# Kernel tuning notes

Hardware: AMD Instinct MI355X
Metric: run time of the kernel (lower is better)

The kernel has to match this reference:

```python
"""One inference step of a 2-layer YOCO-style hybrid decoder trunk serving a prompt group and a sample group with the same weights.

Layer pattern (DEPTH=2): layer 0 = S5 diagonal state-space mixer (mixer A); layer 1 = LongNet-style dilated sliding-window attention (mixer B) reading ONE shared K/V projected from the residual stream after the last A layer. Every layer also cross-attends (4 heads) into 256 memory tokens. Each layer: one combined input projection -> [mixer input | mixer SiLU gate | memory query | memory SiLU gate], one output projection over [gated mixer out | gated memory out], then DeepNorm post-LayerNorm x <- LN(alpha*x + out).

Inputs:
  x_prompt        (BATCH, SEQ, D_MODEL)
  x_sample        (DEC_BATCH, DEC_SEQ, D_MODEL)
  cache_mem_kv    (DEPTH, DEC_BATCH, N_MEM, 2, MEM_HEADS, HEAD_DIM)   per-layer memory keys/values
  state_ssm_re    (N_A_LAYERS, DEC_BATCH, SSM_GROUPS, SSM_STATE)      S5 state, real part
  state_ssm_im    (N_A_LAYERS, DEC_BATCH, SSM_GROUPS, SSM_STATE)      S5 state, imaginary part
  cache_dil1_kv   (DEC_BATCH, min(128, PAST_LEN), 2, HEADS_PER_GROUP, HEAD_DIM)   last rows of shared K/V, group (128,1)
  cache_dil4_kv   (DEC_BATCH, min(512, PAST_LEN), 2, HEADS_PER_GROUP, HEAD_DIM)   group (512,4)
  cache_dil16_kv  (DEC_BATCH, min(2048, PAST_LEN), 2, HEADS_PER_GROUP, HEAD_DIM)  group (2048,16)
  mem_prompt      (BATCH, N_MEM, D_MODEL)
  weights (see setup_inputs)
Returns the tuple:
  y_prompt        (BATCH, SEQ, D_MODEL)
  y_sample        (DEC_BATCH, DEC_SEQ, D_MODEL)
  mem_kv_prompt   (DEPTH, BATCH, N_MEM, 2, MEM_HEADS, HEAD_DIM)
  ssm_re_prompt, ssm_im_prompt   (N_A_LAYERS, BATCH, SSM_GROUPS, SSM_STATE)
  dil1_kv_prompt  (BATCH, min(128, SEQ), 2, HEADS_PER_GROUP, HEAD_DIM)
  dil4_kv_prompt  (BATCH, min(512, SEQ), 2, HEADS_PER_GROUP, HEAD_DIM)
  dil16_kv_prompt (BATCH, min(2048, SEQ), 2, HEADS_PER_GROUP, HEAD_DIM)
  ssm_re_sample, ssm_im_sample   (N_A_LAYERS, DEC_BATCH, SSM_GROUPS, SSM_STATE)
  dil1_kv_sample  (DEC_BATCH, min(128, PAST_LEN + DEC_SEQ), 2, HEADS_PER_GROUP, HEAD_DIM)
  dil4_kv_sample  (DEC_BATCH, min(512, PAST_LEN + DEC_SEQ), 2, HEADS_PER_GROUP, HEAD_DIM)
  dil16_kv_sample (DEC_BATCH, min(2048, PAST_LEN + DEC_SEQ), 2, HEADS_PER_GROUP, HEAD_DIM)
"""
import math
import jax, jax.numpy as jnp
from jax import lax

D_MODEL = 1024
BATCH = 8
SEQ = 2048
DEPTH = 2
DEC_BATCH = 128
DEC_SEQ = 4
PAST_LEN = 2048

N_A_LAYERS = DEPTH // 2
HEAD_DIM = 64
MIX_WIDTH = 3 * D_MODEL // 4
MEM_WIDTH = D_MODEL - MIX_WIDTH
MEM_HEADS = MEM_WIDTH // HEAD_DIM
N_MEM = 256
SSM_GROUP = 16
SSM_GROUPS = MIX_WIDTH // SSM_GROUP
SSM_STATE = 64
DIL_GROUPS = ((128, 1), (512, 4), (2048, 16))
N_DIL = len(DIL_GROUPS)
ATT_HEADS = MIX_WIDTH // HEAD_DIM
HEADS_PER_GROUP = ATT_HEADS // N_DIL
IN_SPLITS = (MIX_WIDTH, 2 * MIX_WIDTH, 2 * MIX_WIDTH + MEM_WIDTH)
IN_WIDTH = 2 * MIX_WIDTH + 2 * MEM_WIDTH
OUT_WIDTH = MIX_WIDTH + MEM_WIDTH
DEEPNORM_ALPHA = (2.0 * DEPTH) ** 0.25
DEEPNORM_BETA = (8.0 * DEPTH) ** -0.25
LN_EPS = 1e-5
SCALE = HEAD_DIM ** -0.5
NEG_INF = -1e30
DT_MIN, DT_MAX = 1e-3, 1e-1


def layer_norm(x, g, b):
    xf = x.astype(jnp.float32)
    mu = jnp.mean(xf, axis=-1, keepdims=True)
    var = jnp.mean(jnp.square(xf - mu), axis=-1, keepdims=True)
    return ((xf - mu) * lax.rsqrt(var + LN_EPS) * g + b).astype(x.dtype)


def alibi_slopes():
    return 2.0 ** (-8.0 * jnp.arange(1, ATT_HEADS + 1, dtype=jnp.float32) / ATT_HEADS)


def _linear_combine(left, right):
    a_l, b_l = left
    a_r, b_r = right
    return a_l * a_r, a_r * b_l + b_r


def s5_branch(u, h0_re, h0_im, lam_re, lam_im, log_dt, b_re, b_im, c_re, c_im, d_skip, w_glu, b_glu):
    """u: (B,T,MIX_WIDTH); h0: (B,G,P). Returns y (B,T,MIX_WIDTH) and final state (re, im)."""
    f32 = jnp.float32
    Bn, T, _ = u.shape
    lam = lax.complex(jnp.minimum(lam_re.astype(f32), -1e-4), lam_im.astype(f32))
    dt = jnp.exp(log_dt.astype(f32))[:, None]
    lam_bar = jnp.exp(lam * dt)
    b_bar = ((lam_bar - 1.0) / lam)[:, :, None] * lax.complex(b_re.astype(f32), b_im.astype(f32))
    c = lax.complex(c_re.astype(f32), c_im.astype(f32))
    h0 = lax.complex(h0_re.astype(f32), h0_im.astype(f32))
    ug = u.astype(f32).reshape(Bn, T, SSM_GROUPS, SSM_GROUP)
    bu = jnp.einsum('btgc,gpc->btgp', ug.astype(jnp.complex64), b_bar)
    bu = bu.at[:, 0].add(lam_bar * h0)
    a = jnp.broadcast_to(lam_bar, bu.shape)
    _, h = lax.associative_scan(_linear_combine, (a, bu), axis=1)
    y = jnp.real(jnp.einsum('btgp,gcp->btgc', h, c)) + d_skip.astype(f32) * ug
    y = jax.nn.gelu(y.reshape(Bn, T, MIX_WIDTH))
    y = y * jax.nn.sigmoid(y @ w_glu.astype(f32) + b_glu.astype(f32))
    h_last = h[:, -1]
    return y, (jnp.real(h_last), jnp.imag(h_last))


def mem_attention(q, mem_k, mem_v):
    """q: (B,T,MEM_WIDTH); mem_k/mem_v: (B,N_MEM,MEM_HEADS,HEAD_DIM)."""
    Bn, T, _ = q.shape
    q = q.reshape(Bn, T, MEM_HEADS, HEAD_DIM)
    s = jnp.einsum('bthe,bmhe->bhtm', q, mem_k).astype(jnp.float32) * SCALE
    p = jax.nn.softmax(s, axis=-1)
    o = jnp.einsum('bhtm,bmhe->bthe', p.astype(mem_v.dtype), mem_v)
    return o.reshape(Bn, T, MEM_WIDTH)


def _dilated_group_full(q, k, v, slopes, window, dil):
    """Causal dilated window attention over a full sequence. q,k,v: (B,S,H,E).
    Position t reads t - m*dil for m = 0..window/dil. Positions are split by residue mod dil;
    inside each residue stream the pattern is a band of window/dil+1 keys, evaluated in
    blocks of n queries against (previous block, current block)."""
    f32 = jnp.float32
    Bn, S, H, E = q.shape
    n = window // dil
    L = S // dil
    nblk = -(-L // n)
    Lp = nblk * n

    def strided(t, front):
        t = t.reshape(Bn, L, dil, H, E).transpose(0, 2, 1, 3, 4)
        return jnp.pad(t, ((0, 0), (0, 0), (front, Lp - L), (0, 0), (0, 0)))

    def banded(t):
        t = strided(t, n).reshape(Bn, dil, nblk + 1, n, H, E)
        return jnp.concatenate([t[:, :, :-1], t[:, :, 1:]], axis=3)

    qb = strided(q, 0).reshape(Bn, dil, nblk, n, H, E)
    kb, vb = banded(k), banded(v)
    i = jnp.arange(n)[:, None]
    u = jnp.arange(2 * n)[None, :]
    delta = i + n - u
    key_pos = (jnp.arange(nblk)[:, None, None] - 1) * n + u
    valid = (delta >= 0) & (delta <= n) & (key_pos >= 0)
    bias = -slopes.astype(f32)[:, None, None] * (delta * dil).astype(f32)
    s = jnp.einsum('brjihe,brjuhe->brjhiu', qb, kb).astype(f32) * SCALE + bias
    s = jnp.where(valid[:, None], s, NEG_INF)
    lse = jax.nn.logsumexp(s, axis=-1)
    p = jnp.exp(s - lse[..., None])
    o = jnp.einsum('brjhiu,brjuhe->brjihe', p.astype(vb.dtype), vb)
    o = o.reshape(Bn, dil, Lp, H, E)[:, :, :L].transpose(0, 2, 1, 3, 4).reshape(Bn, S, H, E)
    lse = lse.transpose(0, 1, 2, 4, 3).reshape(Bn, dil, Lp, H)[:, :, :L]
    lse = lse.transpose(0, 2, 1, 3).reshape(Bn, S, H)
    return o, lse


def _dilated_group_cached(q, k_new, v_new, buf_k, buf_v, slopes, window, dil):
    """Same attention for new tokens reading a window buffer. q,k_new,v_new: (B,T,H,E);
    buf_k/buf_v: (B,Lb,H,E) holding positions P-Lb..P-1."""
    f32 = jnp.float32
    T = q.shape[1]
    Lb = buf_k.shape[1]
    n = window // dil
    kc = jnp.concatenate([buf_k, k_new], axis=1)
    vc = jnp.concatenate([buf_v, v_new], axis=1)
    dist = jnp.arange(n + 1) * dil
    idx = Lb + jnp.arange(T)[:, None] - dist[None, :]
    valid = idx >= 0
    idx = jnp.maximum(idx, 0)
    kg = kc[:, idx]
    vg = vc[:, idx]
    bias = -slopes.astype(f32)[:, None, None] * dist.astype(f32)
    s = jnp.einsum('bthe,btmhe->bhtm', q, kg).astype(f32) * SCALE + bias
    s = jnp.where(valid, s, NEG_INF)
    lse = jax.nn.logsumexp(s, axis=-1)
    p = jnp.exp(s - lse[..., None])
    o = jnp.einsum('bhtm,btmhe->bthe', p.astype(vg.dtype), vg)
    return o, lse.transpose(0, 2, 1)


def _merge_groups(outs, lses):
    w = jax.nn.softmax(jnp.stack(lses, axis=0), axis=0)
    o = jnp.concatenate([outs[g].astype(jnp.float32) * w[g][..., None] for g in range(N_DIL)], axis=2)
    Bn, T = o.shape[0], o.shape[1]
    return o.reshape(Bn, T, MIX_WIDTH)


def dilated_attention_prompt(q, kv):
    slopes = alibi_slopes()
    outs, lses = [], []
    for g, (win, dil) in enumerate(DIL_GROUPS):
        hs = slice(g * HEADS_PER_GROUP, (g + 1) * HEADS_PER_GROUP)
        o, lse = _dilated_group_full(q[:, :, hs], kv[:, :, 0, hs], kv[:, :, 1, hs], slopes[hs], win, dil)
        outs.append(o)
        lses.append(lse)
    return _merge_groups(outs, lses)


def dilated_attention_sample(q, kv, buffers):
    slopes = alibi_slopes()
    outs, lses = [], []
    for g, (win, dil) in enumerate(DIL_GROUPS):
        hs = slice(g * HEADS_PER_GROUP, (g + 1) * HEADS_PER_GROUP)
        buf = buffers[g]
        o, lse = _dilated_group_cached(q[:, :, hs], kv[:, :, 0, hs], kv[:, :, 1, hs],
                                       buf[:, :, 0], buf[:, :, 1], slopes[hs], win, dil)
        outs.append(o)
        lses.append(lse)
    return _merge_groups(outs, lses)


def mixer_layer(x, mem_k, mem_v, branch, w_in, w_out, ln_g, ln_b):
    proj = x @ w_in
    u, gate, mq, mgate = jnp.split(proj, IN_SPLITS, axis=-1)
    y, aux = branch(u)
    y = y.astype(x.dtype) * jax.nn.silu(gate)
    m = mem_attention(mq, mem_k, mem_v).astype(x.dtype) * jax.nn.silu(mgate)
    out = jnp.concatenate([y, m], axis=-1) @ w_out
    return layer_norm(DEEPNORM_ALPHA * x + out, ln_g, ln_b), aux


def run_trunk(x, mem_kv, h0_re, h0_im, attn_fn, w_in, w_out, ln_g, ln_b, ssm_lambda_re, ssm_lambda_im,
              ssm_log_dt, ssm_b_re, ssm_b_im, ssm_c_re, ssm_c_im, ssm_d, w_glu, b_glu, w_kv_shared):
    h_re, h_im = [], []
    kv = None
    for l in range(DEPTH):
        mem_k, mem_v = mem_kv[l][:, :, 0], mem_kv[l][:, :, 1]
        if l < N_A_LAYERS:
            def branch(u, l=l):
                return s5_branch(u, h0_re[l], h0_im[l], ssm_lambda_re[l], ssm_lambda_im[l], ssm_log_dt[l],
                                 ssm_b_re[l], ssm_b_im[l], ssm_c_re[l], ssm_c_im[l], ssm_d[l], w_glu[l], b_glu[l])
            x, (hr, hi) = mixer_layer(x, mem_k, mem_v, branch, w_in[l], w_out[l], ln_g[l], ln_b[l])
            h_re.append(hr)
            h_im.append(hi)
            if l == N_A_LAYERS - 1:
                Bn, T, _ = x.shape
                kv = (x @ w_kv_shared).reshape(Bn, T, 2, ATT_HEADS, HEAD_DIM)
        else:
            def branch(u, kv=kv):
                Bn, T, _ = u.shape
                return attn_fn(u.reshape(Bn, T, ATT_HEADS, HEAD_DIM), kv), None
            x, _ = mixer_layer(x, mem_k, mem_v, branch, w_in[l], w_out[l], ln_g[l], ln_b[l])
    return x, jnp.stack(h_re, axis=0), jnp.stack(h_im, axis=0), kv


def setup_inputs(seed: int = 0) -> dict:
    key = jax.random.key(seed)
    ks = jax.random.split(key, 28)
    f32 = jnp.float32

    def nrm(k, shape, scale=1.0):
        return jax.random.normal(k, shape, f32) * scale

    win_lens = [min(w, PAST_LEN) for (w, _) in DIL_GROUPS]
    n_idx = jnp.arange(SSM_STATE, dtype=f32)
    return {
        "x_prompt": nrm(ks[0], (BATCH, SEQ, D_MODEL)),
        "x_sample": nrm(ks[1], (DEC_BATCH, DEC_SEQ, D_MODEL)),
        "cache_mem_kv": nrm(ks[2], (DEPTH, DEC_BATCH, N_MEM, 2, MEM_HEADS, HEAD_DIM)),
        "state_ssm_re": nrm(ks[3], (N_A_LAYERS, DEC_BATCH, SSM_GROUPS, SSM_STATE), 0.3),
        "state_ssm_im": nrm(ks[4], (N_A_LAYERS, DEC_BATCH, SSM_GROUPS, SSM_STATE), 0.3),
        "cache_dil1_kv": nrm(ks[5], (DEC_BATCH, win_lens[0], 2, HEADS_PER_GROUP, HEAD_DIM)),
        "cache_dil4_kv": nrm(ks[6], (DEC_BATCH, win_lens[1], 2, HEADS_PER_GROUP, HEAD_DIM)),
        "cache_dil16_kv": nrm(ks[7], (DEC_BATCH, win_lens[2], 2, HEADS_PER_GROUP, HEAD_DIM)),
        "mem_prompt": nrm(ks[8], (BATCH, N_MEM, D_MODEL)),
        "w_in": nrm(ks[9], (DEPTH, D_MODEL, IN_WIDTH), D_MODEL ** -0.5),
        "w_out": nrm(ks[10], (DEPTH, OUT_WIDTH, D_MODEL), OUT_WIDTH ** -0.5 * DEEPNORM_BETA),
        "ln_g": 1.0 + nrm(ks[11], (DEPTH, D_MODEL), 0.01),
        "ln_b": nrm(ks[12], (DEPTH, D_MODEL), 0.01),
        "w_mem_kv": jnp.concatenate([nrm(ks[13], (DEPTH, D_MODEL, MEM_WIDTH), D_MODEL ** -0.5),
                                     nrm(ks[14], (DEPTH, D_MODEL, MEM_WIDTH), D_MODEL ** -0.5 * DEEPNORM_BETA)], axis=-1),
        "ssm_lambda_re": -0.5 + nrm(ks[15], (N_A_LAYERS, SSM_GROUPS, SSM_STATE), 0.01),
        "ssm_lambda_im": math.pi * n_idx + nrm(ks[16], (N_A_LAYERS, SSM_GROUPS, SSM_STATE), 0.01),
        "ssm_log_dt": jax.random.uniform(ks[17], (N_A_LAYERS, SSM_GROUPS), f32, math.log(DT_MIN), math.log(DT_MAX)),
        "ssm_b_re": nrm(ks[18], (N_A_LAYERS, SSM_GROUPS, SSM_STATE, SSM_GROUP), (2 * SSM_GROUP) ** -0.5),
        "ssm_b_im": nrm(ks[19], (N_A_LAYERS, SSM_GROUPS, SSM_STATE, SSM_GROUP), (2 * SSM_GROUP) ** -0.5),
        "ssm_c_re": nrm(ks[20], (N_A_LAYERS, SSM_GROUPS, SSM_GROUP, SSM_STATE), 0.5),
        "ssm_c_im": nrm(ks[21], (N_A_LAYERS, SSM_GROUPS, SSM_GROUP, SSM_STATE), 0.5),
        "ssm_d": nrm(ks[22], (N_A_LAYERS, SSM_GROUPS, SSM_GROUP)),
        "w_glu": nrm(ks[23], (N_A_LAYERS, MIX_WIDTH, MIX_WIDTH), MIX_WIDTH ** -0.5),
        "b_glu": nrm(ks[24], (N_A_LAYERS, MIX_WIDTH), 0.01),
        "w_kv_shared": jnp.concatenate([nrm(ks[25], (D_MODEL, MIX_WIDTH), D_MODEL ** -0.5),
                                        nrm(ks[26], (D_MODEL, MIX_WIDTH), D_MODEL ** -0.5 * DEEPNORM_BETA)], axis=-1),
    }


def reference(x_prompt, x_sample, cache_mem_kv, state_ssm_re, state_ssm_im, cache_dil1_kv, cache_dil4_kv,
              cache_dil16_kv, mem_prompt, w_in, w_out, ln_g, ln_b, w_mem_kv, ssm_lambda_re, ssm_lambda_im,
              ssm_log_dt, ssm_b_re, ssm_b_im, ssm_c_re, ssm_c_im, ssm_d, w_glu, b_glu, w_kv_shared):
    weights = (w_in, w_out, ln_g, ln_b, ssm_lambda_re, ssm_lambda_im, ssm_log_dt, ssm_b_re, ssm_b_im,
               ssm_c_re, ssm_c_im, ssm_d, w_glu, b_glu, w_kv_shared)

    Bp = x_prompt.shape[0]
    mem_kv_prompt = jnp.einsum('bmd,ldk->lbmk', mem_prompt, w_mem_kv).reshape(
        DEPTH, Bp, N_MEM, 2, MEM_HEADS, HEAD_DIM)
    zeros = jnp.zeros((N_A_LAYERS, Bp, SSM_GROUPS, SSM_STATE), jnp.float32)
    y_prompt, ssm_re_prompt, ssm_im_prompt, kv_p = run_trunk(
        x_prompt, mem_kv_prompt, zeros, zeros, dilated_attention_prompt, *weights)
    S = kv_p.shape[1]
    win_p = [kv_p[:, S - min(win, S):, :, g * HEADS_PER_GROUP:(g + 1) * HEADS_PER_GROUP]
             for g, (win, _) in enumerate(DIL_GROUPS)]
    dil1_kv_prompt, dil4_kv_prompt, dil16_kv_prompt = win_p

    buffers = (cache_dil1_kv, cache_dil4_kv, cache_dil16_kv)

    def attn_sample(q, kv):
        return dilated_attention_sample(q, kv, buffers)

    y_sample, ssm_re_sample, ssm_im_sample, kv_s = run_trunk(
        x_sample, cache_mem_kv, state_ssm_re, state_ssm_im, attn_sample, *weights)
    win_s = []
    for g, (win, _) in enumerate(DIL_GROUPS):
        full = jnp.concatenate([buffers[g], kv_s[:, :, :, g * HEADS_PER_GROUP:(g + 1) * HEADS_PER_GROUP]], axis=1)
        keep = min(win, full.shape[1])
        win_s.append(full[:, full.shape[1] - keep:])
    dil1_kv_sample, dil4_kv_sample, dil16_kv_sample = win_s

    return (y_prompt, y_sample, mem_kv_prompt, ssm_re_prompt, ssm_im_prompt, dil1_kv_prompt, dil4_kv_prompt,
            dil16_kv_prompt, ssm_re_sample, ssm_im_sample, dil1_kv_sample, dil4_kv_sample, dil16_kv_sample)
```

## Files before the change

### kernel.hip

```cpp
#include <hip/hip_runtime.h>
#include <cstdio>
#include <cstdint>
#include <math.h>
namespace pg8 {
#define PG8_LAS __attribute__((address_space(3)))
typedef unsigned short bf16_t;
typedef short bf16x8 __attribute__((ext_vector_type(8)));
typedef float f32x4 __attribute__((ext_vector_type(4)));
typedef float f32x2 __attribute__((ext_vector_type(2)));
typedef unsigned u32x4 __attribute__((ext_vector_type(4)));
typedef unsigned u32x2 __attribute__((ext_vector_type(2)));
constexpr int BM = 256, BK = 64, HALF = 128, HTB = HALF * BK * 2, STAGE_BYTES = 8 * HTB, NXCD = 8, WGM = 8;

__host__ __device__ __forceinline__ int lds_byte(int r, int c) { const int st = (r >> 4) * 2 + (c >> 5), rr = r & 15, cc = c & 31, ob = rr * 64 + cc * 2; return st * 1024 + (ob ^ (((ob >> 9) & 1) << 5)); }
__host__ __device__ __forceinline__ void stage_rc(int b, int& R, int& C) { const int st = b / 1024, sb = b % 1024, swz = sb ^ (((sb >> 9) & 1) << 5); R = (st >> 1) * 16 + swz / 64; C = (st & 1) * 32 + (swz % 64) / 2; }
__host__ __device__ __forceinline__ int perm32(int rho) { const int n = rho >> 4, i = rho & 15; return 8 * (i >> 2) + 4 * n + (i & 3); }

struct Unit { int pm, pn, gb; };
struct Gemm { const bf16_t* A; const bf16_t* Bt; int lda, ldb, K; size_t bsA, bsB; };

struct StaticOrder {
    int nM, nN, nwg, G, c;
    __device__ void init(int M, int N, int G_, int c_) { nM = M / BM; nN = N / BM; nwg = nM * nN; G = G_; c = c_; }
    __device__ bool next(int i, Unit& u) const {
        const long L = (long)i * G + c; if (L >= nwg) return false;
        int wgid = (int)L; { const int q = nwg / NXCD, r = nwg % NXCD, xcd = wgid % NXCD, off = wgid / NXCD; wgid = (xcd < r ? xcd * (q + 1) : r * (q + 1) + (xcd - r) * q) + off; }
        const int nig = WGM * nN, gid = wgid / nig, fm = gid * WGM, gsz = (nM - fm) < WGM ? (nM - fm) : WGM;
        u.pm = fm + ((wgid % nig) % gsz); u.pn = (wgid % nig) / gsz; u.gb = 0; return true;
    }
};
struct BatchOrder {
    int nM, nwg, G, c;
    __device__ void init(int nB, int nM_, int G_, int c_) { nM = nM_; nwg = nB * nM_; G = G_; c = c_; }
    __device__ bool next(int i, Unit& u) const { const long L = (long)i * G + c; if (L >= nwg) return false; u.gb = (int)L / nM; u.pm = (int)L % nM; u.pn = 0; return true; }
};

__device__ __forceinline__ unsigned cvt_pk_bf16(float lo, float hi) { unsigned r; asm volatile("v_cvt_pk_bf16_f32 %0, %1, %2" : "=v"(r) : "v"(lo), "v"(hi)); return r; }
__device__ __forceinline__ float bf_lo(unsigned w) { return __uint_as_float(w << 16); }
__device__ __forceinline__ float bf_hi(unsigned w) { return __uint_as_float(w & 0xffff0000u); }

template <class Epi, class Sched, bool ALIGN_EPI>
__device__ __forceinline__ void gemm_phase(PG8_LAS unsigned char* lds, const Gemm g, const Sched& S, const Epi& E) {
    const int tid = threadIdx.x, wid = __builtin_amdgcn_readfirstlane(tid >> 6), lane = tid & 63, wr = wid >> 2, wc = wid & 3, fr = lane & 15, fq = lane >> 4;
    const int K = g.K, nt = K / BK;
    unsigned voffA[2], voffB[2];
#pragma unroll
    for (int i = 0; i < 2; ++i) { int R, C; stage_rc(tid * 16 + i * 8192, R, C); const int Rb = Epi::PERM ? ((R & ~31) + perm32(R & 31)) : R;
        voffA[i] = (unsigned)(R * g.lda + C) * 2u; voffB[i] = (unsigned)(Rb * g.ldb + C) * 2u; }
    const size_t kstep = (size_t)(BK * 2);
    const size_t hstepA = (size_t)HALF * g.lda * 2, hstepB = (size_t)HALF * g.ldb * 2;
    const size_t tstepA = 2 * hstepA, tstepB = 2 * hstepB;
    const unsigned ldsw = (unsigned)wid * 1024u;
    const int aoff = lds_byte(wr * 64 + fr, fq * 8), boff = lds_byte(wc * 32 + fr, fq * 8);
#define PG8_SA(b, h) (((b) * 2 + (h)) * HTB)
#define PG8_SB(b, h) ((4 + (b) * 2 + (h)) * HTB)
#define PG8_STAGE(bufoff, gbase, voff) do { _Pragma("unroll") for (int _i = 0; _i < 2; ++_i) \
        __builtin_amdgcn_global_load_lds((const unsigned*)((const char*)(gbase) + (voff)[_i]), (PG8_LAS unsigned*)(lds + (bufoff) + ldsw + _i * 8192), 16, 0, 0); } while (0)
#define PG8_LDA(dst, b, h) do { _Pragma("unroll") for (int m = 0; m < 4; ++m) _Pragma("unroll") for (int k = 0; k < 2; ++k) dst[m][k] = *(const PG8_LAS bf16x8*)(lds + PG8_SA(b, h) + aoff + m * 2048 + k * 1024); } while (0)
#define PG8_LDB(dst, b, h) do { _Pragma("unroll") for (int n = 0; n < 2; ++n) _Pragma("unroll") for (int k = 0; k < 2; ++k) dst[n][k] = *(const PG8_LAS bf16x8*)(lds + PG8_SB(b, h) + boff + n * 2048 + k * 1024); } while (0)
#define PG8_MMA(ai, bj, At, Bt) do { __builtin_amdgcn_s_setprio(1); _Pragma("unroll") for (int m = 0; m < 4; ++m) _Pragma("unroll") for (int n = 0; n < 2; ++n) _Pragma("unroll") for (int k = 0; k < 2; ++k) \
        acc[ai][bj][m][n] = __builtin_amdgcn_mfma_f32_16x16x32_bf16(Bt[n][k], At[m][k], acc[ai][bj][m][n], 0, 0, 0); __builtin_amdgcn_s_setprio(0); } while (0)
#define PG8_WAIT_V(n) asm volatile("s_waitcnt vmcnt(" #n ")" ::: "memory")
#define PG8_WAIT_L(n) asm volatile("s_waitcnt lgkmcnt(" #n ")" ::: "memory")
#define PG8_BAR __builtin_amdgcn_s_barrier()
#define PG8_SCHED __builtin_amdgcn_sched_barrier(0)
#define PG8_APTR(u) ((const char*)g.A + ((size_t)(u).gb * g.bsA) * 2 + (size_t)(u).pm * tstepA)
#define PG8_BPTR(u) ((const char*)g.Bt + ((size_t)(u).gb * g.bsB) * 2 + (size_t)(u).pn * tstepB)
    Unit cur, nxt; int ui = 0;
    if (!S.next(0, cur)) return;
    f32x4 acc[2][2][4][2];
#pragma unroll
    for (int a = 0; a < 2; ++a)
#pragma unroll
        for (int b = 0; b < 2; ++b)
#pragma unroll
            for (int m = 0; m < 4; ++m)
#pragma unroll
                for (int n = 0; n < 2; ++n) acc[a][b][m][n] = (f32x4){0.f, 0.f, 0.f, 0.f};
    bf16x8 At[4][2], B0[2][2], B1[2][2];
    const char* cA = PG8_APTR(cur); const char* cB = PG8_BPTR(cur);
    PG8_STAGE(PG8_SB(0, 0), cB, voffB); PG8_STAGE(PG8_SB(0, 1), cB + hstepB, voffB); PG8_STAGE(PG8_SA(0, 0), cA, voffA); PG8_STAGE(PG8_SA(0, 1), cA + hstepA, voffA);
    if (wr == 1) PG8_BAR;
    PG8_WAIT_V(2); PG8_BAR;
    PG8_STAGE(PG8_SB(1, 0), cB + kstep, voffB); PG8_STAGE(PG8_SA(1, 0), cA + kstep, voffA); PG8_STAGE(PG8_SB(1, 1), cB + hstepB + kstep, voffB);
    PG8_WAIT_V(6); PG8_BAR;
    for (;;) {
        const bool has_next = S.next(ui + 1, nxt);
        const char* nA = has_next ? PG8_APTR(nxt) : cA; const char* nB = has_next ? PG8_BPTR(nxt) : cB;
        for (int t = 0; t < nt; t += 2) {
            const bool last = (t == nt - 2);
            const char* a1 = cA + (size_t)(t + 1) * kstep;
            const char* a2 = last ? nA : cA + (size_t)(t + 2) * kstep; const char* b2 = last ? nB : cB + (size_t)(t + 2) * kstep;
            const char* a3 = a2 + kstep; const char* b3 = b2 + kstep;
            PG8_LDB(B0, 0, 0); PG8_LDB(B1, 0, 1); PG8_SCHED; PG8_LDA(At, 0, 0); PG8_STAGE(PG8_SA(1, 1), a1 + hstepA, voffA);
            PG8_WAIT_V(8); PG8_WAIT_L(0); PG8_BAR; PG8_MMA(0, 0, At, B0); PG8_MMA(0, 1, At, B1); PG8_BAR; PG8_SCHED;
            PG8_LDA(At, 0, 1); PG8_STAGE(PG8_SB(0, 0), b2, voffB); PG8_STAGE(PG8_SB(0, 1), b2 + hstepB, voffB); PG8_STAGE(PG8_SA(0, 0), a2, voffA);
            PG8_WAIT_V(8); PG8_WAIT_L(0); PG8_BAR; PG8_MMA(1, 0, At, B0); PG8_MMA(1, 1, At, B1); PG8_BAR; PG8_SCHED;
            PG8_LDB(B0, 1, 0); PG8_LDB(B1, 1, 1); PG8_SCHED; PG8_LDA(At, 1, 0); PG8_STAGE(PG8_SA(0, 1), a2 + hstepA, voffA);
            PG8_WAIT_V(8); PG8_WAIT_L(0); PG8_BAR; PG8_MMA(0, 0, At, B0); PG8_MMA(0, 1, At, B1); PG8_BAR; PG8_SCHED;
            PG8_LDA(At, 1, 1); PG8_STAGE(PG8_SB(1, 0), b3, voffB); PG8_STAGE(PG8_SB(1, 1), b3 + hstepB, voffB); PG8_STAGE(PG8_SA(1, 0), a3, voffA);
            PG8_WAIT_V(8); PG8_WAIT_L(0); PG8_BAR; PG8_MMA(1, 0, At, B0); PG8_MMA(1, 1, At, B1); PG8_BAR; PG8_SCHED;
        }
        if constexpr (ALIGN_EPI) { if (wr == 0) PG8_BAR; }
        E(acc, cur, wr, wc, fr, fq);
        if (!has_next) break;
#pragma unroll
        for (int a = 0; a < 2; ++a)
#pragma unroll
            for (int b = 0; b < 2; ++b)
#pragma unroll
                for (int m = 0; m < 4; ++m)
#pragma unroll
                    for (int n = 0; n < 2; ++n) acc[a][b][m][n] = (f32x4){0.f, 0.f, 0.f, 0.f};
        cur = nxt; cA = nA; cB = nB; ++ui;
        if constexpr (ALIGN_EPI) { if (wr == 1) PG8_BAR; }
    }
    PG8_WAIT_V(0);
    if constexpr (!ALIGN_EPI) { if (wr == 0) PG8_BAR; }
    PG8_BAR;
#undef PG8_SA
#undef PG8_SB
#undef PG8_STAGE
#undef PG8_LDA
#undef PG8_LDB
#undef PG8_MMA
#undef PG8_WAIT_V
#undef PG8_WAIT_L
#undef PG8_BAR
#undef PG8_SCHED
#undef PG8_APTR
#undef PG8_BPTR
}
}
constexpr int NWAVES = 8;
constexpr int DM = 1024, BP = 8, SEQ = 2048, BS = 128, TS = 4;
constexpr int MP = BP * SEQ, MS = BS * TS, MT = MP + MS;
constexpr int INW = 2048, MIX = 768, NMEM = 256, NG = 48, NP = 64, NC = 16, NH = 12;
constexpr int PRW = 1280;
constexpr int KVW = 3584;
constexpr int UGK = 384;
constexpr float ALPHA = 1.41421356237309515f, LN_EPS = 1e-5f;
constexpr size_t O_Y = 0, O_MEMKV = 17301504, O_SRE_P = 19398656, O_SIM_P = 19423232, O_D1P = 19447808, O_D4P = 19972096,
                 O_D16P = 22069248, O_SRE_S = 30457856, O_SIM_S = 30851072, O_D1S = 31244288, O_D4S = 39632896, O_D16S = 73187328;
constexpr size_t MiB = 1u << 20;
constexpr size_t WS_CTL = 0, CTL_ZERO_BYTES = 1 * MiB;
constexpr size_t WS_WIN0 = 1 * MiB;
constexpr size_t WS_WB1 = 5 * MiB;
constexpr size_t WS_WOUT0 = 12 * MiB;
constexpr size_t WS_WOUT1 = 14 * MiB;
constexpr size_t WS_WGLU = 16 * MiB;
constexpr size_t WS_WMEM = 18 * MiB;
constexpr size_t WS_MEMB = 20 * MiB;
constexpr size_t WS_PT = 24 * MiB;
constexpr size_t WS_TQ = 30 * MiB;
constexpr size_t WS_TAB = 39 * MiB;
constexpr size_t WS_MKVB = 40 * MiB;
constexpr size_t WS_XB = 44 * MiB;
constexpr size_t WS_UGH = 78 * MiB;
constexpr size_t WS_US = 114 * MiB;
constexpr size_t WS_PROJR = 115 * MiB;
constexpr size_t WS_SST = 157 * MiB;
constexpr size_t WS_Y = 181 * MiB;
constexpr size_t WS_A1 = 206 * MiB;
constexpr size_t WS_R = 240 * MiB;
constexpr size_t WS_X1 = 307 * MiB;
constexpr size_t WS_X1B = 374 * MiB;
constexpr size_t WS_KVP = 408 * MiB;
constexpr size_t WS_ATT = 524 * MiB;
constexpr size_t WS_LSE = 549 * MiB;
constexpr size_t WS_END = 551 * MiB;
constexpr int TB_L16R = 0, TB_L16I = 3072, TB_LBR = 6144, TB_LBI = 9216, TB_BBR = 12288, TB_BBI = 12288 + 49152;
constexpr int CW_BAR = 4096;

constexpr int RING_OFF = 0, RING_BYTES = 131072;
constexpr int LDSCTL_OFF = RING_BYTES, MISC_OFF = LDSCTL_OFF + 320;
constexpr int LDS_BYTES = 147456;

#define GAS __attribute__((address_space(1)))
#define LAS __attribute__((address_space(3)))
typedef unsigned short bf16;
typedef unsigned v4u __attribute__((ext_vector_type(4)));
typedef unsigned v2u __attribute__((ext_vector_type(2)));
typedef float f32x4 __attribute__((ext_vector_type(4)));
typedef short bf16x8 __attribute__((ext_vector_type(8)));
typedef GAS unsigned gu32;
#define RLX_AGENT __ATOMIC_RELAXED, __HIP_MEMORY_SCOPE_AGENT
#define LDS_WAIT() asm volatile("s_waitcnt lgkmcnt(0)" ::: "memory")
#define VM_WAIT() asm volatile("s_waitcnt vmcnt(0)" ::: "memory")
__device__ __forceinline__ unsigned f2bf(float f) { unsigned u = __builtin_bit_cast(unsigned, f); return (u + 0x7fffu + ((u >> 16) & 1u)) >> 16; }
__device__ __forceinline__ unsigned pk2(float lo, float hi) { return f2bf(lo) | (f2bf(hi) << 16); }
__device__ __forceinline__ float bf2f(unsigned short h) { return __uint_as_float((unsigned)h << 16); }

#define XB_TMO      128
#define XB_XCNT(j)  (256  + 64 * (j))
#define XB_XSUB(j)  (1280 + 64 * (j))
#define XB_XGEN(j)  (2304 + 64 * (j))
#define XB_TOP      3328
#define XB_TOPGEN   3392
#define XCD_BAR_WORDS 3456
#define XB_SPIN_CAP (1u << 18)
__device__ __forceinline__ unsigned xb_ld(unsigned* p)              { return __hip_atomic_load(p, __ATOMIC_RELAXED, __HIP_MEMORY_SCOPE_AGENT); }
__device__ __forceinline__ unsigned xb_add(unsigned* p, unsigned v) { return __hip_atomic_fetch_add(p, v, __ATOMIC_RELAXED, __HIP_MEMORY_SCOPE_AGENT); }
__device__ __forceinline__ unsigned xb_xcc_id() { return (unsigned)__builtin_amdgcn_s_getreg((3 << 11) | 20) & 0xFu; }
#define XB_SPIN(cond, bar) do { unsigned _sp = 0; while (cond) { __builtin_amdgcn_s_sleep(1); \
    if ((++_sp & 255u) == 0u) { if (xb_ld(&(bar)[XB_TMO])) break; if (_sp > XB_SPIN_CAP) { atomicAdd(&(bar)[XB_TMO], 1u); break; } } } } while (0)
struct XcdBarrier { unsigned* bar; unsigned x; volatile LAS unsigned* st; };
__device__ __forceinline__ XcdBarrier xcd_barrier_post(unsigned* bar, volatile LAS unsigned* st) {
    XcdBarrier b; b.bar = bar; b.x = xb_xcc_id(); b.st = st;
    if (threadIdx.x == 0) (void)xb_add(&bar[XB_XCNT(b.x)], 1u);
    return b;
}
__device__ __forceinline__ void xcd_barrier_complete(unsigned* bar, unsigned x, unsigned& nloc, unsigned& nx) {
    const unsigned G = gridDim.x * gridDim.y * gridDim.z;
    unsigned sum, cnt, mine, sp = 0u;
    for (;;) {
        sum = 0u; cnt = 0u; mine = 0u;
#pragma unroll
        for (unsigned j = 0; j < 16; ++j) { const unsigned c = xb_ld(&bar[XB_XCNT(j)]); sum += c; cnt += (c > 0u) ? 1u : 0u; mine = (j == x) ? c : mine; }
        if (sum == G) break;
        __builtin_amdgcn_s_sleep(1);
        if ((++sp & 255u) == 0u) { if (xb_ld(&bar[XB_TMO])) break; if (sp > XB_SPIN_CAP) { atomicAdd(&bar[XB_TMO], 1u); break; } }
    }
    nloc = mine > 0u ? mine : 1u; nx = cnt > 0u ? cnt : 1u;
}
__device__ __forceinline__ void xcd_barrier(const XcdBarrier& b) {
    asm volatile("s_waitcnt vmcnt(0)" ::: "memory");
    __syncthreads();
    if (threadIdx.x == 0) {
        unsigned* bar = b.bar;
        __builtin_amdgcn_s_waitcnt(0);
        unsigned nloc = b.st[0], nx = b.st[1];
        if (nloc == 0u) { xcd_barrier_complete(bar, b.x, nloc, nx); b.st[0] = nloc; b.st[1] = nx; }
        const unsigned old = xb_add(&bar[XB_XSUB(b.x)], 1u);
        const unsigned gen = old / nloc;
        if (old + 1u == (gen + 1u) * nloc) {
            __builtin_amdgcn_fence(__ATOMIC_RELEASE, "agent");
            asm volatile("s_waitcnt vmcnt(0)" ::: "memory");
            const unsigned og = xb_add(&bar[XB_TOP], 1u);
            const unsigned tg = og / nx;
            if (og + 1u == (tg + 1u) * nx) xb_add(&bar[XB_TOPGEN], 1u);
            else XB_SPIN(xb_ld(&bar[XB_TOPGEN]) == tg, bar);
            __builtin_amdgcn_fence(__ATOMIC_ACQUIRE, "agent");
            xb_add(&bar[XB_XGEN(b.x)], 1u);
            asm volatile("s_waitcnt vmcnt(0)" ::: "memory");
        } else {
            XB_SPIN(xb_ld(&bar[XB_XGEN(b.x)]) == gen, bar);
            __builtin_amdgcn_fence(__ATOMIC_ACQUIRE, "agent");
            asm volatile("s_waitcnt vmcnt(0)" ::: "memory");
        }
    }
    __syncthreads();
}

struct Frame {
    LAS unsigned char* lds;
    volatile LAS unsigned* MISC;
    gu32* ctl;
    int tid, lane, wave;
    int vcu, G;
    unsigned char* ws;
    float* out;
};
__device__ __forceinline__ float wave_sum(float v) {
#pragma unroll
    for (int o = 1; o < 64; o <<= 1) v += __shfl_xor(v, o);
    return v;
}
__device__ __forceinline__ float wave_max(float v) {
#pragma unroll
    for (int o = 1; o < 64; o <<= 1) v = fmaxf(v, __shfl_xor(v, o));
    return v;
}
__device__ __forceinline__ int opaque_i(int x) { asm volatile("" : "+v"(x)); return x; }
__device__ __forceinline__ void p0_transpose_item(const float* W, int K, int N, bf16* WT, int row_off, LAS float* scr, int item, int lane) {
    const int nblk = N / 32, kb = item / nblk, nb = item % nblk, k0 = 64 * kb, n0 = 32 * nb;
#pragma unroll 8
    for (int i = 0; i < 32; ++i) { const int kk = 2 * i + (lane >> 5); scr[kk * 33 + (lane & 31)] = W[(size_t)(k0 + kk) * N + n0 + (lane & 31)]; }
    LDS_WAIT(); asm volatile("" ::: "memory");
    const int c = lane & 7;
#pragma unroll
    for (int j = 0; j < 4; ++j) { const int n = (lane >> 3) + 8 * j; const LAS float* s = scr + (8 * c) * 33 + n;
        v4u o; o.x = pk2(s[0 * 33], s[1 * 33]); o.y = pk2(s[2 * 33], s[3 * 33]); o.z = pk2(s[4 * 33], s[5 * 33]); o.w = pk2(s[6 * 33], s[7 * 33]);
        *(GAS v4u*)(WT + (size_t)(row_off + n0 + n) * K + k0 + 8 * c) = o; }
    LDS_WAIT(); asm volatile("" ::: "memory");
}
__device__ __forceinline__ void row_to_bf16(const float* xrow, bf16* orow, int lane) {
    const GAS f32x4* xr = (const GAS f32x4*)xrow + lane;
    GAS unsigned long long* o8 = (GAS unsigned long long*)orow + lane;
#pragma unroll
    for (int j = 0; j < 4; ++j) { const f32x4 v = xr[64 * j]; o8[64 * j] = (unsigned long long)pk2(v.x, v.y) | ((unsigned long long)pk2(v.z, v.w) << 32); }
}
__device__ __forceinline__ void s5_tables_group(int g, const float* lam_re, const float* lam_im, const float* log_dt, const float* b_re, const float* b_im,
                                                const float* c_re, const float* c_im, const float* dsk, bf16* PT, bf16* TQ, float* TAB, LAS float* L, int tid) {
    LAS float* pwr = L;
    LAS float* pwi = L + 1088;
    LAS float* cre = L + 2176;
    LAS float* cim = L + 3200;
    LAS float* bbr = L + 4224;
    LAS float* bbi = L + 5248;
    LAS float* dk = L + 6272;
    LAS float* Kd = L + 6288;
    {
        const int p = tid & 63, dd = tid >> 6, gp = g * 64 + p;
        const double lr = fmin((double)lam_re[gp], -1e-4), li = (double)lam_im[gp], dt = exp((double)log_dt[g]);
        for (int d = dd; d <= 16; d += 8) {
            const double mag = exp((double)d * lr * dt), ang = (double)d * li * dt;
            pwr[d * 64 + p] = (float)(mag * cos(ang)); pwi[d * 64 + p] = (float)(mag * sin(ang));
            if (d == 16) { TAB[TB_L16R + gp] = (float)(mag * cos(ang)); TAB[TB_L16I + gp] = (float)(mag * sin(ang)); }
            if (d == 1) { TAB[TB_LBR + gp] = (float)(mag * cos(ang)); TAB[TB_LBI + gp] = (float)(mag * sin(ang)); }
        }
        if (dd == 0) {
            const double mag = exp(lr * dt), ang = li * dt, zr = mag * cos(ang), zi = mag * sin(ang);
            const double a = zr - 1.0, b = zi, den = lr * lr + li * li;
            const double cr = (a * lr + b * li) / den, ci = (b * lr - a * li) / den;
            for (int c = 0; c < 16; ++c) {
                const double br = b_re[gp * 16 + c], bi = b_im[gp * 16 + c];
                const float vr = (float)(cr * br - ci * bi), vi = (float)(cr * bi + ci * br);
                bbr[p * 16 + c] = vr; bbi[p * 16 + c] = vi;
                TAB[TB_BBR + gp * 16 + c] = vr; TAB[TB_BBI + gp * 16 + c] = vi;
            }
        }
        for (int i = tid; i < 1024; i += 512) { cre[i] = c_re[g * 1024 + i]; cim[i] = c_im[g * 1024 + i]; }
        if (tid < 16) dk[tid] = dsk[g * 16 + tid];
    }
    __syncthreads();
    for (int r = 0; r < 8; ++r) {
        const int idx = tid + 512 * r, d = idx >> 8, c = (idx >> 4) & 15, c2 = idx & 15;
        float s = 0.f;
        for (int p = 0; p < 64; ++p) {
            const float zr = cre[c * 64 + p] * pwr[d * 64 + p] - cim[c * 64 + p] * pwi[d * 64 + p];
            const float zi = cre[c * 64 + p] * pwi[d * 64 + p] + cim[c * 64 + p] * pwr[d * 64 + p];
            s += zr * bbr[p * 16 + c2] - zi * bbi[p * 16 + c2];
        }
        Kd[idx] = s;
    }
    __syncthreads();
    bf16* tq = TQ + (size_t)g * 256 * 384;
    for (int q = tid; q < 256 * 48; q += 512) {
        const int row = q / 48, kc = (q % 48) * 8, j = row >> 4, c = row & 15;
        float v[8];
        if (kc < 256) {
            const int i = kc >> 4, c0 = kc & 15;
#pragma unroll
            for (int e = 0; e < 8; ++e) { float x = 0.f; if (i <= j) { x = Kd[((j - i) << 8) + (c << 4) + c0 + e]; if (i == j && c == c0 + e) x += dk[c]; } v[e] = x; }
        } else {
            const int n0 = kc - 256;
#pragma unroll
            for (int e = 0; e < 8; ++e) { const int n = n0 + e, p = n & 63;
                const float zr = cre[c * 64 + p] * pwr[(j + 1) * 64 + p] - cim[c * 64 + p] * pwi[(j + 1) * 64 + p];
                const float zi = cre[c * 64 + p] * pwi[(j + 1) * 64 + p] + cim[c * 64 + p] * pwr[(j + 1) * 64 + p];
                v[e] = n < 64 ? zr : -zi; }
        }
        v4u o; o.x = pk2(v[0], v[1]); o.y = pk2(v[2], v[3]); o.z = pk2(v[4], v[5]); o.w = pk2(v[6], v[7]);
        *(GAS v4u*)(tq + (size_t)row * 384 + kc) = o;
    }
    bf16* pt = PT + (size_t)g * 256 * 256;
    for (int q = tid; q < 256 * 32; q += 512) {
        const int n = q >> 5, kc = (q & 31) * 8, i = kc >> 4, c0 = kc & 15, p = n & 63;
        float v[8];
#pragma unroll
        for (int e = 0; e < 8; ++e) {
            float x = 0.f;
            if (n < 128) { const float ar = pwr[(15 - i) * 64 + p], ai = pwi[(15 - i) * 64 + p], br = bbr[p * 16 + c0 + e], bi = bbi[p * 16 + c0 + e];
                x = n < 64 ? (ar * br - ai * bi) : (ar * bi + ai * br); }
            v[e] = x;
        }
        v4u o; o.x = pk2(v[0], v[1]); o.y = pk2(v[2], v[3]); o.z = pk2(v[4], v[5]); o.w = pk2(v[6], v[7]);
        *(GAS v4u*)(pt + (size_t)n * 256 + kc) = o;
    }
    __syncthreads();
}
__device__ __forceinline__ void copy_cache(const float* buf, float* out, int win, int gthread, int nthreads) {
    const size_t per_b = (size_t)(win - 4) * 128;
    const size_t total = per_b * BS;
    for (size_t i = gthread; i < total; i += nthreads) {
        const size_t b = i / per_b, r = i % per_b;
        const f32x4 v = __builtin_nontemporal_load((const f32x4*)buf + b * (size_t)win * 128 + 512 + r);
        __builtin_nontemporal_store(v, (f32x4*)out + b * (size_t)win * 128 + r);
    }
}
__device__ __forceinline__ void p0_prologue(Frame& F, const float* const* in) {
    const int gw = F.vcu * NWAVES + F.wave, NGW = F.G * NWAVES;
    if (F.vcu < NG)
        s5_tables_group(F.vcu, in[14], in[15], in[16], in[17], in[18], in[19], in[20], in[21], (bf16*)(F.ws + WS_PT), (bf16*)(F.ws + WS_TQ), (float*)(F.ws + WS_TAB),
                        (LAS float*)(F.lds + RING_OFF), F.tid);
    LAS float* scr = (LAS float*)(F.lds + RING_OFF + F.wave * 16384);
    constexpr int I0 = 16 * 64, I1 = 16 * 48, I2 = 16 * 64, I3 = 16 * 32, I4 = 16 * 32, I5 = 12 * 24, I6 = 16 * 16, I7 = 16 * 16;
    constexpr int NITEMS = I0 + I1 + I2 + I3 + I4 + I5 + I6 + I7;
    const float* w_in = in[9]; const float* w_out = in[10]; const float* w_mem = in[13]; const float* w_glu = in[22]; const float* w_kv = in[24];
    for (int it = gw; it < NITEMS; it += NGW) {
        int r = it;
        if (r < I0) { p0_transpose_item(w_in, 1024, 2048, (bf16*)(F.ws + WS_WIN0), 0, scr, r, F.lane); continue; } r -= I0;
        if (r < I1) { p0_transpose_item(w_kv, 1024, 1536, (bf16*)(F.ws + WS_WB1), 0, scr, r, F.lane); continue; } r -= I1;
        if (r < I2) { p0_transpose_item(w_in + (size_t)1024 * 2048, 1024, 2048, (bf16*)(F.ws + WS_WB1), 1536, scr, r, F.lane); continue; } r -= I2;
        if (r < I3) { p0_transpose_item(w_out, 1024, 1024, (bf16*)(F.ws + WS_WOUT0), 0, scr, r, F.lane); continue; } r -= I3;
        if (r < I4) { p0_transpose_item(w_out + (size_t)1024 * 1024, 1024, 1024, (bf16*)(F.ws + WS_WOUT1), 0, scr, r, F.lane); continue; } r -= I4;
        if (r < I5) { p0_transpose_item(w_glu, 768, 768, (bf16*)(F.ws + WS_WGLU), 0, scr, r, F.lane); continue; } r -= I5;
        if (r < I6) { p0_transpose_item(w_mem, 1024, 512, (bf16*)(F.ws + WS_WMEM), 0, scr, r, F.lane); continue; } r -= I6;
        p0_transpose_item(w_mem + (size_t)1024 * 512, 1024, 512, (bf16*)(F.ws + WS_WMEM), 512, scr, r, F.lane);
    }
    for (int m = gw; m < MT + BP * NMEM; m += NGW) {
        if (m < MP) row_to_bf16(in[0] + (size_t)m * DM, (bf16*)(F.ws + WS_XB) + (size_t)m * DM, F.lane);
        else if (m < MT) row_to_bf16(in[1] + (size_t)(m - MP) * DM, (bf16*)(F.ws + WS_XB) + (size_t)m * DM, F.lane);
        else row_to_bf16(in[8] + (size_t)(m - MT) * DM, (bf16*)(F.ws + WS_MEMB) + (size_t)(m - MT) * DM, F.lane);
    }
}

struct EpiProj0 {
    static constexpr bool PERM = true;
    bf16* UGH; bf16* US; bf16* PROJR;
    __device__ __forceinline__ void operator()(const pg8::f32x4 (&acc)[2][2][4][2], const pg8::Unit& u, int wr, int wc, int fr, int fq) const {
        const int row0 = u.pm * 256 + wr * 64 + fr, col0 = u.pn * 256 + wc * 32 + 8 * fq;
#pragma unroll
        for (int ai = 0; ai < 2; ++ai)
#pragma unroll
            for (int m = 0; m < 4; ++m) {
                const int row = row0 + ai * 128 + m * 16;
#pragma unroll
                for (int bj = 0; bj < 2; ++bj) {
                    const int col = col0 + bj * 128;
                    const pg8::f32x4 v0 = acc[ai][bj][m][0], v1 = acc[ai][bj][m][1];
                    pg8::u32x4 w; w.x = pg8::cvt_pk_bf16(v0[0], v0[1]); w.y = pg8::cvt_pk_bf16(v0[2], v0[3]); w.z = pg8::cvt_pk_bf16(v1[0], v1[1]); w.w = pg8::cvt_pk_bf16(v1[2], v1[3]);
                    bf16* dst;
                    if (u.pn < 3) {
                        if (u.pm < 64) { const int b = row >> 11, t = row & 2047, g = col >> 4;
                            dst = UGH + ((size_t)(g * 1024 + b * 128 + (t >> 4)) * UGK + (t & 15) * 16 + (col & 15)); }
                        else dst = US + (size_t)(row - MP) * MIX + col;
                    } else dst = PROJR + (size_t)row * PRW + (col - MIX);
                    *(pg8::u32x4*)dst = w;
                }
            }
    }
};
struct EpiMemKV {
    static constexpr bool PERM = false;
    float* out; bf16* MKVB;
    __device__ __forceinline__ void operator()(const pg8::f32x4 (&acc)[2][2][4][2], const pg8::Unit& u, int wr, int wc, int fr, int fq) const {
        const int row0 = u.pm * 256 + wr * 64 + fr, col0 = u.pn * 256 + wc * 32 + 4 * fq;
#pragma unroll
        for (int ai = 0; ai < 2; ++ai)
#pragma unroll
            for (int m = 0; m < 4; ++m) {
                const int row = row0 + ai * 128 + m * 16;
#pragma unroll
                for (int bj = 0; bj < 2; ++bj)
#pragma unroll
                    for (int n = 0; n < 2; ++n) {
                        const int col = col0 + bj * 128 + n * 16, l = col >> 9, k = col & 511;
                        const size_t idx = ((size_t)l * 2048 + row) * 512 + k;
                        const pg8::f32x4 v = acc[ai][bj][m][n];
                        *(pg8::f32x4*)(out + O_MEMKV + idx) = v;
                        pg8::u32x2 w; w.x = pg8::cvt_pk_bf16(v[0], v[1]); w.y = pg8::cvt_pk_bf16(v[2], v[3]);
                        *(pg8::u32x2*)(MKVB + idx) = w;
                    }
            }
    }
};
__device__ __forceinline__ float fast_sigmoid(float x) { return __builtin_amdgcn_rcpf(1.f + __builtin_amdgcn_exp2f(-1.4426950408889634f * x)); }
__device__ __forceinline__ float fast_silu(float x) { return x * fast_sigmoid(x); }
__device__ __forceinline__ float fast_gelu_tanh(float x) { const float z = 0.7978845608028654f * (x + 0.044715f * x * x * x); return x * fast_sigmoid(2.f * z); }
struct EpiS {
    static constexpr bool PERM = false;
    float* SST;
    __device__ __forceinline__ void operator()(const pg8::f32x4 (&acc)[2][2][4][2], const pg8::Unit& u, int wr, int wc, int fr, int fq) const {
        const int row0 = u.pm * 256 + wr * 64 + fr, col0 = wc * 32 + 4 * fq;
#pragma unroll
        for (int ai = 0; ai < 2; ++ai)
#pragma unroll
            for (int m = 0; m < 4; ++m) {
                const int row = row0 + ai * 128 + m * 16;
#pragma unroll
                for (int n = 0; n < 2; ++n) *(pg8::f32x4*)(SST + ((size_t)(u.gb * 1024 + row) * 128 + col0 + n * 16)) = acc[ai][0][m][n];
            }
    }
};
__device__ __forceinline__ void s5_carry_scan(const pg8::Unit& u, const float* SST, bf16* UGH, const float* TAB, float* out, int tid) {
    if (tid < 128) {
        const int bl = tid >> 6, p = tid & 63, g = u.gb, b = 2 * u.pm + bl;
        const float lr = TAB[TB_L16R + g * 64 + p], li = TAB[TB_L16I + g * 64 + p];
        float hr = 0.f, hi = 0.f;
        const float* s = SST + (size_t)(g * 1024 + b * 128) * 128 + p;
        bf16* h = UGH + (size_t)(g * 1024 + b * 128) * UGK + 256 + p;
#pragma unroll 8
        for (int k = 0; k < 128; ++k) {
            h[(size_t)k * UGK] = (bf16)f2bf(hr); h[(size_t)k * UGK + 64] = (bf16)f2bf(hi);
            const float sr = s[(size_t)k * 128], si = s[(size_t)k * 128 + 64];
            const float nr = lr * hr - li * hi + sr, ni = lr * hi + li * hr + si;
            hr = nr; hi = ni;
        }
        out[O_SRE_P + (size_t)(b * 48 + g) * 64 + p] = hr; out[O_SIM_P + (size_t)(b * 48 + g) * 64 + p] = hi;
    }
}
struct EpiY {
    static constexpr bool PERM = true;
    bf16* Y;
    __device__ __forceinline__ void operator()(const pg8::f32x4 (&acc)[2][2][4][2], const pg8::Unit& u, int wr, int wc, int fr, int fq) const {
        const int row0 = u.pm * 256 + wr * 64 + fr, col0 = wc * 32 + 8 * fq;
#pragma unroll
        for (int ai = 0; ai < 2; ++ai)
#pragma unroll
            for (int m = 0; m < 4; ++m) {
                const int R = row0 + ai * 128 + m * 16, b = R >> 7, k = R & 127;
#pragma unroll
                for (int bj = 0; bj < 2; ++bj) {
                    const int col = col0 + bj * 128, j = col >> 4, c0 = col & 15;
                    const pg8::f32x4 v0 = acc[ai][bj][m][0], v1 = acc[ai][bj][m][1];
                    pg8::u32x4 w;
                    w.x = pg8::cvt_pk_bf16(fast_gelu_tanh(v0[0]), fast_gelu_tanh(v0[1])); w.y = pg8::cvt_pk_bf16(fast_gelu_tanh(v0[2]), fast_gelu_tanh(v0[3]));
                    w.z = pg8::cvt_pk_bf16(fast_gelu_tanh(v1[0]), fast_gelu_tanh(v1[1])); w.w = pg8::cvt_pk_bf16(fast_gelu_tanh(v1[2]), fast_gelu_tanh(v1[3]));
                    *(pg8::u32x4*)(Y + ((size_t)(b * 2048 + k * 16 + j) * MIX + u.gb * 16 + c0)) = w;
                }
            }
    }
};
__device__ __forceinline__ void s5_sample_task(int b, int g, const float* const* in, const float* TAB, const bf16* US, bf16* Y, float* out, int lane) {
    const int gp = g * 64 + lane;
    const float lr = TAB[TB_LBR + gp], li = TAB[TB_LBI + gp];
    float br[16], bi[16], cr[16], ci[16];
#pragma unroll
    for (int q = 0; q < 4; ++q) { const f32x4 a = *(const f32x4*)(TAB + TB_BBR + gp * 16 + 4 * q), c = *(const f32x4*)(TAB + TB_BBI + gp * 16 + 4 * q);
        br[4 * q] = a.x; br[4 * q + 1] = a.y; br[4 * q + 2] = a.z; br[4 * q + 3] = a.w; bi[4 * q] = c.x; bi[4 * q + 1] = c.y; bi[4 * q + 2] = c.z; bi[4 * q + 3] = c.w; }
#pragma unroll
    for (int c = 0; c < 16; ++c) { cr[c] = in[19][(size_t)(g * 16 + c) * 64 + lane]; ci[c] = in[20][(size_t)(g * 16 + c) * 64 + lane]; }
    float hr = in[3][(size_t)(b * 48 + g) * 64 + lane], hi = in[4][(size_t)(b * 48 + g) * 64 + lane];
    float v[64];
#pragma unroll
    for (int t = 0; t < 4; ++t) {
        const bf16* up = US + (size_t)(b * 4 + t) * MIX + g * 16;
        const v4u u0 = *(const v4u*)up, u1 = *(const v4u*)(up + 8);
        float uu[16];
        uu[0] = pg8::bf_lo(u0.x); uu[1] = pg8::bf_hi(u0.x); uu[2] = pg8::bf_lo(u0.y); uu[3] = pg8::bf_hi(u0.y); uu[4] = pg8::bf_lo(u0.z); uu[5] = pg8::bf_hi(u0.z); uu[6] = pg8::bf_lo(u0.w); uu[7] = pg8::bf_hi(u0.w);
        uu[8] = pg8::bf_lo(u1.x); uu[9] = pg8::bf_hi(u1.x); uu[10] = pg8::bf_lo(u1.y); uu[11] = pg8::bf_hi(u1.y); uu[12] = pg8::bf_lo(u1.z); uu[13] = pg8::bf_hi(u1.z); uu[14] = pg8::bf_lo(u1.w); uu[15] = pg8::bf_hi(u1.w);
        float bur = 0.f, bui = 0.f;
#pragma unroll
        for (int c = 0; c < 16; ++c) { bur += br[c] * uu[c]; bui += bi[c] * uu[c]; }
        const float nr = lr * hr - li * hi + bur, ni = lr * hi + li * hr + bui;
        hr = nr; hi = ni;
#pragma unroll
        for (int c = 0; c < 16; ++c) v[t * 16 + c] = cr[c] * hr - ci[c] * hi;
    }
    out[O_SRE_S + (size_t)(b * 48 + g) * 64 + lane] = hr; out[O_SIM_S + (size_t)(b * 48 + g) * 64 + lane] = hi;
#define TR_STEP(N, MSK, SH) { const bool bit = (lane >> SH) & 1; _Pragma("unroll") for (int i = 0; i < N / 2; ++i) { const float send = bit ? v[i] : v[i + N / 2]; const float keep = bit ? v[i + N / 2] : v[i]; v[i] = keep + __shfl_xor(send, MSK); } }
    TR_STEP(64, 32, 5) TR_STEP(32, 16, 4) TR_STEP(16, 8, 3) TR_STEP(8, 4, 2) TR_STEP(4, 2, 1) TR_STEP(2, 1, 0)
#undef TR_STEP
    const int t = lane >> 4, c = lane & 15;
    const float uv = bf2f(US[(size_t)(b * 4 + t) * MIX + g * 16 + c]);
    const float y = v[0] + in[21][g * 16 + c] * uv;
    Y[(size_t)(MP + b * 4 + t) * MIX + g * 16 + c] = (bf16)f2bf(fast_gelu_tanh(y));
}
struct EpiGlu {
    static constexpr bool PERM = true;
    const bf16* Y; const bf16* PROJR; const float* b_glu; bf16* A1;
    __device__ __forceinline__ void operator()(const pg8::f32x4 (&acc)[2][2][4][2], const pg8::Unit& u, int wr, int wc, int fr, int fq) const {
        const int row0 = u.pm * 256 + wr * 64 + fr, col0 = u.pn * 256 + wc * 32 + 8 * fq;
#pragma unroll
        for (int bj = 0; bj < 2; ++bj) {
            const int col = col0 + bj * 128;
            const pg8::f32x4 b0 = *(const pg8::f32x4*)(b_glu + col), b1 = *(const pg8::f32x4*)(b_glu + col + 4);
#pragma unroll
            for (int ai = 0; ai < 2; ++ai)
#pragma unroll
                for (int m = 0; m < 4; ++m) {
                    const int row = row0 + ai * 128 + m * 16;
                    const pg8::u32x4 yv = *(const pg8::u32x4*)(Y + (size_t)row * MIX + col);
                    const pg8::u32x4 gv = *(const pg8::u32x4*)(PROJR + (size_t)row * PRW + col);
                    const pg8::f32x4 z0 = acc[ai][bj][m][0] + b0, z1 = acc[ai][bj][m][1] + b1;
                    float o[8];
                    o[0] = pg8::bf_lo(yv.x) * fast_sigmoid(z0[0]) * fast_silu(pg8::bf_lo(gv.x)); o[1] = pg8::bf_hi(yv.x) * fast_sigmoid(z0[1]) * fast_silu(pg8::bf_hi(gv.x));
                    o[2] = pg8::bf_lo(yv.y) * fast_sigmoid(z0[2]) * fast_silu(pg8::bf_lo(gv.y)); o[3] = pg8::bf_hi(yv.y) * fast_sigmoid(z0[3]) * fast_silu(pg8::bf_hi(gv.y));
                    o[4] = pg8::bf_lo(yv.z) * fast_sigmoid(z1[0]) * fast_silu(pg8::bf_lo(gv.z)); o[5] = pg8::bf_hi(yv.z) * fast_sigmoid(z1[1]) * fast_silu(pg8::bf_hi(gv.z));
                    o[6] = pg8::bf_lo(yv.w) * fast_sigmoid(z1[2]) * fast_silu(pg8::bf_lo(gv.w)); o[7] = pg8::bf_hi(yv.w) * fast_sigmoid(z1[3]) * fast_silu(pg8::bf_hi(gv.w));
                    pg8::u32x4 w; w.x = pg8::cvt_pk_bf16(o[0], o[1]); w.y = pg8::cvt_pk_bf16(o[2], o[3]); w.z = pg8::cvt_pk_bf16(o[4], o[5]); w.w = pg8::cvt_pk_bf16(o[6], o[7]);
                    *(pg8::u32x4*)(A1 + (size_t)row * DM + col) = w;
                }
        }
    }
};

typedef float f32x16 __attribute__((ext_vector_type(16)));
typedef short v4i16_t __attribute__((ext_vector_type(4)));
__device__ __forceinline__ f32x16 qk_tile(const bf16* krow, const bf16x8 (&qf)[4], int hh) {
    f32x16 acc = {};
#pragma unroll
    for (int ks = 0; ks < 4; ++ks) { const bf16x8 kf = *(const bf16x8*)(krow + 16 * ks + 8 * hh); acc = __builtin_amdgcn_mfma_f32_32x32x16_bf16(kf, qf[ks], acc, 0, 0, 0); }
    return acc;
}
template <class VRow> __device__ __forceinline__ void stage_v_tile(LAS unsigned char* vl, const VRow& vrow, int lane) {
    v4u tmp[4];
#pragma unroll
    for (int i = 0; i < 4; ++i) { const int piece = lane + 64 * i, key = piece >> 3, ch = piece & 7; tmp[i] = *(const v4u*)(vrow(key) + ch * 8); }
#pragma unroll
    for (int i = 0; i < 4; ++i) { const int piece = lane + 64 * i; *(LAS v4u*)(vl + piece * 16) = tmp[i]; }
}
__device__ __forceinline__ void pv_tile(f32x16 (&o)[2], const f32x16& p, const LAS unsigned char* vl, int lane) {
    const int hh = lane >> 5, gq = lane >> 4, q = (lane & 15) >> 2, pp = lane & 3;
    const LAS unsigned char* base = vl + (4 * hh + q) * 128 + (16 * (gq & 1) + 4 * pp) * 2;
#pragma unroll
    for (int s = 0; s < 2; ++s) {
        pg8::u32x4 pw; pw.x = pg8::cvt_pk_bf16(p[8 * s + 0], p[8 * s + 1]); pw.y = pg8::cvt_pk_bf16(p[8 * s + 2], p[8 * s + 3]);
        pw.z = pg8::cvt_pk_bf16(p[8 * s + 4], p[8 * s + 5]); pw.w = pg8::cvt_pk_bf16(p[8 * s + 6], p[8 * s + 7]);
        const bf16x8 pa = __builtin_bit_cast(bf16x8, pw);
#pragma unroll
        for (int db = 0; db < 2; ++db) {
            const v4i16_t lo = __builtin_amdgcn_ds_read_tr16_b64_v4i16((LAS v4i16_t*)(base + (16 * s) * 128 + db * 64));
            const v4i16_t hi = __builtin_amdgcn_ds_read_tr16_b64_v4i16((LAS v4i16_t*)(base + (16 * s + 8) * 128 + db * 64));
            const bf16x8 vf = (bf16x8){lo[0], lo[1], lo[2], lo[3], hi[0], hi[1], hi[2], hi[3]};
            o[db] = __builtin_amdgcn_mfma_f32_32x32x16_bf16(pa, vf, o[db], 0, 0, 0);
        }
    }
}
__device__ __forceinline__ float half_max(float v) { return fmaxf(v, __shfl_xor(v, 32)); }
__device__ __forceinline__ float half_sum(float v) { return v + __shfl_xor(v, 32); }

__device__ __forceinline__ void mem_attn_prompt_task(int b, int h, int qblk, const bf16* qbase, const bf16* gbase, int qpitch, const bf16* mkv  ,
                                                     bf16* A1, LAS unsigned char* vl, int lane) {
    const int qi = lane & 31, hh = lane >> 5;
    const size_t qrow = (size_t)b * SEQ + qblk * 32 + qi;
    bf16x8 qf[4];
#pragma unroll
    for (int ks = 0; ks < 4; ++ks) qf[ks] = *(const bf16x8*)(qbase + qrow * qpitch + h * 64 + 16 * ks + 8 * hh);
    float mx = -1e30f;
#pragma unroll 2
    for (int kt = 0; kt < 8; ++kt) {
        const f32x16 st = qk_tile(mkv + (size_t)(kt * 32 + qi) * 512 + h * 64, qf, hh);
#pragma unroll
        for (int r = 0; r < 16; ++r) mx = fmaxf(mx, st[r]);
    }
    mx = half_max(mx);
    const float c2 = 0.125f * 1.4426950408889634f;
    float l = 0.f;
    f32x16 o[2] = {};
#pragma unroll 1
    for (int kt = 0; kt < 8; ++kt) {
        f32x16 st = qk_tile(mkv + (size_t)(kt * 32 + qi) * 512 + h * 64, qf, hh);
#pragma unroll
        for (int r = 0; r < 16; ++r) { const float e = __builtin_amdgcn_exp2f((st[r] - mx) * c2); st[r] = e; l += e; }
        stage_v_tile(vl, [&](int key) { return mkv + (size_t)(kt * 32 + key) * 512 + 256 + h * 64; }, lane);
        LDS_WAIT();
        pv_tile(o, st, vl, lane);
        LDS_WAIT();
    }
    l = half_sum(l);
    const float il = 1.f / l;
#pragma unroll
    for (int r = 0; r < 16; ++r) {
        const int q = (r & 3) + 8 * (r >> 2) + 4 * hh;
        const float ilq = __shfl(il, q);
        const size_t row = (size_t)b * SEQ + qblk * 32 + q;
#pragma unroll
        for (int db = 0; db < 2; ++db) {
            const int d = db * 32 + qi;
            const float gate = bf2f(gbase[row * qpitch + h * 64 + d]);
            A1[row * DM + MIX + h * 64 + d] = (bf16)f2bf(o[db][r] * ilq * fast_silu(gate));
        }
    }
}
__device__ __forceinline__ void mem_attn_sample_task(int srow, int h, const bf16* qbase, const bf16* gbase, int qpitch, const float* cache_l  ,
                                                     bf16* A1, LAS float* scr, int lane) {
    const size_t row = (size_t)MP + srow;
    const float* kv = cache_l + (size_t)(srow / TS) * NMEM * 512;
    LAS float* qs = scr; LAS float* ps = scr + 64;
    qs[lane] = bf2f(qbase[row * qpitch + h * 64 + lane]);
    LDS_WAIT();
    float s[4]; float mx = -1e30f;
#pragma unroll
    for (int mm = 0; mm < 4; ++mm) {
        const float* k = kv + (size_t)(mm * 64 + lane) * 512 + h * 64;
        float a = 0.f;
#pragma unroll 4
        for (int e = 0; e < 64; e += 4) { const f32x4 kk = *(const f32x4*)(k + e); a += qs[e] * kk.x + qs[e + 1] * kk.y + qs[e + 2] * kk.z + qs[e + 3] * kk.w; }
        s[mm] = a * 0.125f; mx = fmaxf(mx, s[mm]);
    }
    mx = wave_max(mx);
    float sum = 0.f;
#pragma unroll
    for (int mm = 0; mm < 4; ++mm) { s[mm] = __expf(s[mm] - mx); sum += s[mm]; }
    sum = wave_sum(sum);
    const float inv = 1.f / sum;
#pragma unroll
    for (int mm = 0; mm < 4; ++mm) ps[mm * 64 + lane] = s[mm] * inv;
    LDS_WAIT();
    float o = 0.f;
#pragma unroll 8
    for (int m = 0; m < NMEM; ++m) o += ps[m] * kv[(size_t)m * 512 + 256 + h * 64 + lane];
    const float gate = bf2f(gbase[row * qpitch + h * 64 + lane]);
    A1[row * DM + MIX + h * 64 + lane] = (bf16)f2bf(o * fast_silu(gate));
    LDS_WAIT();
}
__device__ __forceinline__ void mem_attn_phase(Frame& F, int layer, const bf16* qbase, const bf16* gbase, int qpitch, const float* cache_mem, bf16* A1) {
    const int gw = F.vcu * NWAVES + F.wave, NGW = F.G * NWAVES;
    const int lane = opaque_i(F.lane);
    LAS unsigned char* wl = F.lds + RING_OFF + F.wave * 16384;
    const bf16* mkvb = (const bf16*)(F.ws + WS_MKVB) + (size_t)layer * BP * NMEM * 512;
    constexpr int NT_P = BP * 4 * (SEQ / 32);
    constexpr int NT_S = MS * 4;
    for (int t = gw; t < NT_P + NT_S; t += NGW) {
        if (t < NT_P) { const int qblk = t % (SEQ / 32), bh = t / (SEQ / 32), h = bh & 3, b = bh >> 2;
            mem_attn_prompt_task(b, h, qblk, qbase, gbase, qpitch, mkvb + (size_t)b * NMEM * 512, A1, wl, lane); }
        else { const int ts = t - NT_P; mem_attn_sample_task(ts >> 2, ts & 3, qbase, gbase, qpitch, cache_mem + (size_t)layer * BS * NMEM * 512, A1, (LAS float*)(wl + 8192), lane); }
    }
}
struct EpiR {
    static constexpr bool PERM = false;
    const float* xa; const float* xb; float* R;
    __device__ __forceinline__ void operator()(const pg8::f32x4 (&acc)[2][2][4][2], const pg8::Unit& u, int wr, int wc, int fr, int fq) const {
        const int row0 = u.pm * 256 + wr * 64 + fr, col0 = u.pn * 256 + wc * 32 + 4 * fq;
        const float* xs = u.pm < 64 ? xa + (size_t)row0 * DM : xb + (size_t)(row0 - MP) * DM;
#pragma unroll
        for (int ai = 0; ai < 2; ++ai)
#pragma unroll
            for (int m = 0; m < 4; ++m) {
                const size_t ro = (size_t)(ai * 128 + m * 16) * DM;
#pragma unroll
                for (int bj = 0; bj < 2; ++bj)
#pragma unroll
                    for (int n = 0; n < 2; ++n) {
                        const int col = col0 + bj * 128 + n * 16;
                        const pg8::f32x4 xv = *(const pg8::f32x4*)(xs + ro + col);
                        *(pg8::f32x4*)(R + (size_t)row0 * DM + ro + col) = xv * ALPHA + acc[ai][bj][m][n];
                    }
            }
    }
};
__device__ __forceinline__ void ln_phase(Frame& F, const float* R, const float* gam, const float* bet, float* o32, bf16* ob) {
    const int gw = F.vcu * NWAVES + F.wave, NGW = F.G * NWAVES;
    const int lane_ = opaque_i(F.lane);
    f32x4 gv[4], bv[4];
#pragma unroll
    for (int j = 0; j < 4; ++j) { gv[j] = *((const f32x4*)gam + lane_ + 64 * j); bv[j] = *((const f32x4*)bet + lane_ + 64 * j); }
    for (int m = gw; m < MT; m += NGW) {
        const f32x4* xr = (const f32x4*)(R + (size_t)m * DM) + lane_;
        f32x4 v[4]; float s = 0.f;
#pragma unroll
        for (int j = 0; j < 4; ++j) { v[j] = xr[64 * j]; s += (v[j].x + v[j].y) + (v[j].z + v[j].w); }
        const float mean = wave_sum(s) * (1.f / DM); float s2 = 0.f;
#pragma unroll
        for (int j = 0; j < 4; ++j) { v[j] = v[j] - mean; s2 += (v[j].x * v[j].x + v[j].y * v[j].y) + (v[j].z * v[j].z + v[j].w * v[j].w); }
        const float rstd = 1.f / sqrtf(wave_sum(s2) * (1.f / DM) + LN_EPS);
#pragma unroll
        for (int j = 0; j < 4; ++j) {
            const f32x4 o = v[j] * rstd * gv[j] + bv[j];
            *((f32x4*)(o32 + (size_t)m * DM) + lane_ + 64 * j) = o;
            if (ob) { v2u w; w.x = pk2(o.x, o.y); w.y = pk2(o.z, o.w); *((v2u*)(ob + (size_t)m * DM) + lane_ + 64 * j) = w; }
        }
    }
}
struct EpiKVQ {
    static constexpr bool PERM = true;
    bf16* KVP; float* out;
    __device__ __forceinline__ void operator()(const pg8::f32x4 (&acc)[2][2][4][2], const pg8::Unit& u, int wr, int wc, int fr, int fq) const {
        const int row0 = u.pm * 256 + wr * 64 + fr, colt = wc * 32 + 8 * fq;
        const bool iskv = u.pn < 6;
        const int s = u.pn >= 3 ? 1 : 0, g = u.pn - 3 * s;
        const int win = g == 0 ? 128 : (g == 1 ? 512 : 2048);
        const size_t obase_p = g == 0 ? O_D1P : (g == 1 ? O_D4P : O_D16P), obase_s = g == 0 ? O_D1S : (g == 1 ? O_D4S : O_D16S);
#pragma unroll
        for (int ai = 0; ai < 2; ++ai)
#pragma unroll
            for (int m = 0; m < 4; ++m) {
                const int row = row0 + ai * 128 + m * 16;
#pragma unroll
                for (int bj = 0; bj < 2; ++bj) {
                    const int ct = colt + bj * 128;
                    const pg8::f32x4 v0 = acc[ai][bj][m][0], v1 = acc[ai][bj][m][1];
                    pg8::u32x4 w; w.x = pg8::cvt_pk_bf16(v0[0], v0[1]); w.y = pg8::cvt_pk_bf16(v0[2], v0[3]); w.z = pg8::cvt_pk_bf16(v1[0], v1[1]); w.w = pg8::cvt_pk_bf16(v1[2], v1[3]);
                    *(pg8::u32x4*)(KVP + (size_t)row * KVW + u.pn * 256 + ct) = w;
                    if (iskv) {
                        float* dst = nullptr;
                        if (u.pm < 64) { const int b = row >> 11, t = row & 2047;
                            if (t >= SEQ - win) dst = out + obase_p + ((size_t)(b * win + (t - (SEQ - win))) * 2 + s) * 256 + ct; }
                        else { const int rs = row - MP, b = rs >> 2, t = rs & 3;
                            dst = out + obase_s + ((size_t)(b * win + (win - 4 + t)) * 2 + s) * 256 + ct; }
                        if (dst) { *(pg8::f32x4*)dst = v0; *(pg8::f32x4*)(dst + 4) = v1; }
                    }
                }
            }
    }
};
__device__ __forceinline__ void dil_attn_prompt_task(int b, int h, int x, const bf16* KVP, bf16* ATT, float* LSE, LAS unsigned char* vl, int lane) {
    const int qi = lane & 31, hh = lane >> 5, g = h >> 2;
    const int dil = g == 0 ? 1 : (g == 1 ? 4 : 16), nb = (SEQ / 32) / dil;
    const int r = x / nb, i0 = (x % nb) * 32;
    const float slope2 = __builtin_amdgcn_exp2f(-8.0f * (float)(h + 1) / 12.0f) * (float)dil * 1.4426950408889634f;
    const float c2 = 0.125f * 1.4426950408889634f;
    const bf16* base = KVP + (size_t)b * SEQ * KVW + h * 64;
    const size_t qrow = (size_t)(r + dil * (i0 + qi)) * KVW;
    bf16x8 qf[4];
#pragma unroll
    for (int ks = 0; ks < 4; ++ks) qf[ks] = *(const bf16x8*)(base + qrow + 1536 + 16 * ks + 8 * hh);
    const int kt0 = i0 >= 128 ? 0 : (128 - i0) / 32;
    float mx = -1e30f;
#pragma unroll 1
    for (int kt = kt0; kt < 5; ++kt) {
        int ik = i0 - 128 + 32 * kt + qi; ik = ik < 0 ? 0 : ik;
        const f32x16 st = qk_tile(base + (size_t)(r + dil * ik) * KVW, qf, hh);
#pragma unroll
        for (int rr = 0; rr < 16; ++rr) {
            const int kk = (rr & 3) + 8 * (rr >> 2) + 4 * hh, m = qi + 128 - 32 * kt - kk;
            const bool ok = m >= 0 && m <= 128 && (i0 - 128 + 32 * kt + kk) >= 0;
            const float s2 = st[rr] * c2 - slope2 * (float)m;
            mx = ok ? fmaxf(mx, s2) : mx;
        }
    }
    mx = half_max(mx);
    float l = 0.f;
    f32x16 o[2] = {};
#pragma unroll 1
    for (int kt = kt0; kt < 5; ++kt) {
        int ik = i0 - 128 + 32 * kt + qi; ik = ik < 0 ? 0 : ik;
        f32x16 st = qk_tile(base + (size_t)(r + dil * ik) * KVW, qf, hh);
#pragma unroll
        for (int rr = 0; rr < 16; ++rr) {
            const int kk = (rr & 3) + 8 * (rr >> 2) + 4 * hh, m = qi + 128 - 32 * kt - kk;
            const bool ok = m >= 0 && m <= 128 && (i0 - 128 + 32 * kt + kk) >= 0;
            const float e = ok ? __builtin_amdgcn_exp2f(st[rr] * c2 - slope2 * (float)m - mx) : 0.f;
            st[rr] = e; l += e;
        }
        const int ikb = i0 - 128 + 32 * kt;
        stage_v_tile(vl, [&](int key) { int i = ikb + key; i = i < 0 ? 0 : i; return base + (size_t)(r + dil * i) * KVW + 768; }, lane);
        LDS_WAIT();
        pv_tile(o, st, vl, lane);
        LDS_WAIT();
    }
    l = half_sum(l);
    const float il = 1.f / l;
    if (hh == 0) LSE[((size_t)b * SEQ + r + dil * (i0 + qi)) * NH + h] = mx + __builtin_amdgcn_logf(l);
#pragma unroll
    for (int rr = 0; rr < 16; ++rr) {
        const int q = (rr & 3) + 8 * (rr >> 2) + 4 * hh;
        const float ilq = __shfl(il, q);
        const size_t row = (size_t)b * SEQ + r + dil * (i0 + q);
#pragma unroll
        for (int db = 0; db < 2; ++db) ATT[row * MIX + h * 64 + db * 32 + qi] = (bf16)f2bf(o[db][rr] * ilq);
    }
}
__device__ __forceinline__ void dil_attn_sample_task(int srow, int h, const bf16* KVP, const float* buf1, const float* buf4, const float* buf16, bf16* ATT, float* LSE, LAS float* scr, int lane) {
    const int g = h >> 2, hq = h & 3;
    const int dil = g == 0 ? 1 : (g == 1 ? 4 : 16), Lb = g == 0 ? 128 : (g == 1 ? 512 : 2048);
    const float* buf = g == 0 ? buf1 : (g == 1 ? buf4 : buf16);
    const float slope = __builtin_amdgcn_exp2f(-8.0f * (float)(h + 1) / 12.0f);
    const int b = srow >> 2, t = srow & 3;
    const size_t row = (size_t)MP + srow;
    LAS float* qs = scr; LAS float* ps = scr + 64;
    qs[lane] = bf2f(KVP[row * KVW + 1536 + h * 64 + lane]);
    LDS_WAIT();
    float s[3]; float mx = -1e30f;
#pragma unroll
    for (int mm = 0; mm < 3; ++mm) {
        const int m = mm * 64 + lane;
        s[mm] = -1e30f;
        if (m <= 128) {
            const int idx = Lb + t - m * dil;
            float a = 0.f;
            if (idx < Lb) { const float* kp = buf + ((size_t)b * Lb + idx) * 512 + hq * 64;
#pragma unroll 4
                for (int e = 0; e < 64; e += 4) { const f32x4 kk = *(const f32x4*)(kp + e); a += qs[e] * kk.x + qs[e + 1] * kk.y + qs[e + 2] * kk.z + qs[e + 3] * kk.w; } }
            else { const bf16* kp = KVP + ((size_t)MP + b * 4 + (idx - Lb)) * KVW + h * 64;
#pragma unroll 4
                for (int e = 0; e < 64; e += 2) { const unsigned w = *(const unsigned*)(kp + e); a += qs[e] * pg8::bf_lo(w) + qs[e + 1] * pg8::bf_hi(w); } }
            s[mm] = a * 0.125f - slope * (float)(m * dil);
        }
        mx = fmaxf(mx, s[mm]);
    }
    mx = wave_max(mx);
    float sum = 0.f;
#pragma unroll
    for (int mm = 0; mm < 3; ++mm) { const int m = mm * 64 + lane; s[mm] = m <= 128 ? __expf(s[mm] - mx) : 0.f; sum += s[mm]; }
    sum = wave_sum(sum);
    const float inv = 1.f / sum;
#pragma unroll
    for (int mm = 0; mm < 3; ++mm) { const int m = mm * 64 + lane; if (m <= 128) ps[m] = s[mm] * inv; }
    LDS_WAIT();
    float o = 0.f;
#pragma unroll 4
    for (int m = 0; m <= 128; ++m) {
        const int idx = Lb + t - m * dil;
        const float v = idx < Lb ? buf[((size_t)b * Lb + idx) * 512 + 256 + hq * 64 + lane] : bf2f(KVP[((size_t)MP + b * 4 + (idx - Lb)) * KVW + 768 + h * 64 + lane]);
        o += ps[m] * v;
    }
    ATT[row * MIX + h * 64 + lane] = (bf16)f2bf(o);
    if (lane == 0) LSE[row * NH + h] = (mx + __logf(sum)) * 1.4426950408889634f;
    LDS_WAIT();
}
__device__ __forceinline__ void dil_attn_phase(Frame& F, const float* const* in) {
    const int gw = F.vcu * NWAVES + F.wave, NGW = F.G * NWAVES;
    const int lane = opaque_i(F.lane);
    LAS unsigned char* wl = F.lds + RING_OFF + F.wave * 16384;
    const bf16* KVP = (const bf16*)(F.ws + WS_KVP); bf16* ATT = (bf16*)(F.ws + WS_ATT); float* LSE = (float*)(F.ws + WS_LSE);
    constexpr int NT_P = BP * NH * (SEQ / 32);
    constexpr int NT_S = MS * NH;
    for (int t = gw; t < NT_P + NT_S; t += NGW) {
        if (t < NT_P) { const int x = t % (SEQ / 32), bh = t / (SEQ / 32), h = bh % NH, b = bh / NH; dil_attn_prompt_task(b, h, x, KVP, ATT, LSE, wl, lane); }
        else { const int ts = t - NT_P; dil_attn_sample_task(ts / NH, ts % NH, KVP, in[5], in[6], in[7], ATT, LSE, (LAS float*)(wl + 8192), lane); }
    }
}
__device__ __forceinline__ void merge_gate_phase(Frame& F) {
    const bf16* KVP = (const bf16*)(F.ws + WS_KVP); const bf16* ATT = (const bf16*)(F.ws + WS_ATT); const float* LSE = (const float*)(F.ws + WS_LSE); bf16* A1 = (bf16*)(F.ws + WS_A1);
    const size_t gt = (size_t)F.vcu * NWAVES * 64 + opaque_i(F.tid), nth = (size_t)F.G * NWAVES * 64;
    for (size_t i = gt; i < (size_t)MT * (MIX / 8); i += nth) {
        const size_t row = i / (MIX / 8); const int c = (int)(i % (MIX / 8)) * 8, h = c >> 6, j = h & 3;
        const float l0 = LSE[row * NH + j], l1 = LSE[row * NH + 4 + j], l2 = LSE[row * NH + 8 + j];
        const float mx = fmaxf(l0, fmaxf(l1, l2));
        const float den = __builtin_amdgcn_exp2f(l0 - mx) + __builtin_amdgcn_exp2f(l1 - mx) + __builtin_amdgcn_exp2f(l2 - mx);
        const float w = __builtin_amdgcn_exp2f(LSE[row * NH + h] - mx) / den;
        const v4u av = *(const v4u*)(ATT + row * MIX + c), gv = *(const v4u*)(KVP + row * KVW + 2304 + c);
        v4u o;
        o.x = pk2(pg8::bf_lo(av.x) * w * fast_silu(pg8::bf_lo(gv.x)), pg8::bf_hi(av.x) * w * fast_silu(pg8::bf_hi(gv.x)));
        o.y = pk2(pg8::bf_lo(av.y) * w * fast_silu(pg8::bf_lo(gv.y)), pg8::bf_hi(av.y) * w * fast_silu(pg8::bf_hi(gv.y)));
        o.z = pk2(pg8::bf_lo(av.z) * w * fast_silu(pg8::bf_lo(gv.z)), pg8::bf_hi(av.z) * w * fast_silu(pg8::bf_hi(gv.z)));
        o.w = pk2(pg8::bf_lo(av.w) * w * fast_silu(pg8::bf_lo(gv.w)), pg8::bf_hi(av.w) * w * fast_silu(pg8::bf_hi(gv.w)));
        *(v4u*)(A1 + row * DM + c) = o;
    }
}
struct Args { const float* in[25]; float* out; unsigned char* ws; int ph_lo, ph_hi; };
__global__ void __launch_bounds__(NWAVES * 64, 2) fwd(Args args) {
    extern __shared__ __attribute__((aligned(16))) unsigned char lds[];
    Frame F;
    F.lds = (LAS unsigned char*)lds;
    F.MISC = (volatile LAS unsigned*)(F.lds + MISC_OFF);
    F.tid = threadIdx.x; F.lane = F.tid & 63; F.wave = __builtin_amdgcn_readfirstlane(F.tid >> 6);
    F.G = gridDim.x; { const int bx = blockIdx.x; F.vcu = (F.G % 8 == 0) ? (bx % 8) * (F.G / 8) + bx / 8 : bx; }
    F.ws = args.ws; F.out = args.out;
    F.ctl = (gu32*)(F.ws + WS_CTL);
    for (int u = F.tid; u < (LDS_BYTES - LDSCTL_OFF) / 4; u += NWAVES * 64) ((LAS unsigned*)(F.lds + LDSCTL_OFF))[u] = 0u;
    __syncthreads();
    XcdBarrier bar = xcd_barrier_post((unsigned*)(F.ctl + CW_BAR), F.MISC + 8);
    const int lo = args.ph_lo, hi = args.ph_hi;
#define IN(k) (lo <= (k) && (k) < hi)
#define BOTH(k) (IN(k) && IN((k) + 1))
    if (IN(0)) { p0_prologue(F, args.in);
        { const int gt = F.vcu * NWAVES * 64 + F.tid, nth = F.G * NWAVES * 64;
          copy_cache(args.in[5], F.out + O_D1S, 128, gt, nth); copy_cache(args.in[6], F.out + O_D4S, 512, gt, nth); copy_cache(args.in[7], F.out + O_D16S, 2048, gt, nth); }
 if (BOTH(0)) xcd_barrier(bar); }
    if (IN(1)) {
        {
            pg8::Gemm g{(const bf16*)(F.ws + WS_XB), (const bf16*)(F.ws + WS_WIN0), 1024, 1024, 1024, 0, 0};
            pg8::StaticOrder S; S.init(MT, INW, F.G, (int)blockIdx.x);
            EpiProj0 E{(bf16*)(F.ws + WS_UGH), (bf16*)(F.ws + WS_US), (bf16*)(F.ws + WS_PROJR)};
            pg8::gemm_phase<EpiProj0, pg8::StaticOrder, true>(F.lds + RING_OFF, g, S, E);
        }
        {
            pg8::Gemm g{(const bf16*)(F.ws + WS_MEMB), (const bf16*)(F.ws + WS_WMEM), 1024, 1024, 1024, 0, 0};
            pg8::StaticOrder S; S.init(BP * NMEM, 1024, F.G, (int)((blockIdx.x + 192u) % (unsigned)F.G));
            EpiMemKV E{F.out, (bf16*)(F.ws + WS_MKVB)};
            pg8::gemm_phase<EpiMemKV, pg8::StaticOrder, true>(F.lds + RING_OFF, g, S, E);
        }
        if (BOTH(1)) xcd_barrier(bar);
    }
    if (IN(2)) {
        pg8::Gemm g{(const bf16*)(F.ws + WS_UGH), (const bf16*)(F.ws + WS_PT), UGK, 256, 256, (size_t)1024 * UGK, (size_t)256 * 256};
        pg8::BatchOrder S; S.init(NG, 4, F.G, (int)blockIdx.x);
        EpiS E{(float*)(F.ws + WS_SST)};
        pg8::gemm_phase<EpiS, pg8::BatchOrder, true>(F.lds + RING_OFF, g, S, E);
        if (BOTH(2)) xcd_barrier(bar);
    }
    if (IN(3)) {
        pg8::Gemm g{(const bf16*)(F.ws + WS_UGH), (const bf16*)(F.ws + WS_TQ), UGK, UGK, UGK, (size_t)1024 * UGK, (size_t)256 * UGK};
        pg8::BatchOrder S; S.init(NG, 4, F.G, (int)blockIdx.x);
        { pg8::Unit u; for (int i = 0; S.next(i, u); ++i) s5_carry_scan(u, (const float*)(F.ws + WS_SST), (bf16*)(F.ws + WS_UGH), (const float*)(F.ws + WS_TAB), F.out, F.tid); }
        VM_WAIT(); __syncthreads();
        EpiY E{(bf16*)(F.ws + WS_Y)};
        pg8::gemm_phase<EpiY, pg8::BatchOrder, true>(F.lds + RING_OFF, g, S, E);
        if ((int)blockIdx.x >= NG * 4) {
            const int nw = (F.G - NG * 4) * NWAVES;
            for (int task = ((int)blockIdx.x - NG * 4) * NWAVES + F.wave; task < BS * NG; task += nw)
                s5_sample_task(task / NG, task % NG, args.in, (const float*)(F.ws + WS_TAB), (const bf16*)(F.ws + WS_US), (bf16*)(F.ws + WS_Y), F.out, F.lane);
        }
        if (BOTH(3)) xcd_barrier(bar);
    }
    if (IN(4)) {
        pg8::Gemm g{(const bf16*)(F.ws + WS_Y), (const bf16*)(F.ws + WS_WGLU), MIX, MIX, MIX, 0, 0};
        pg8::StaticOrder S; S.init(MT, MIX, F.G, (int)blockIdx.x);
        EpiGlu E{(const bf16*)(F.ws + WS_Y), (const bf16*)(F.ws + WS_PROJR), args.in[23], (bf16*)(F.ws + WS_A1)};
        pg8::gemm_phase<EpiGlu, pg8::StaticOrder, true>(F.lds + RING_OFF, g, S, E);
        mem_attn_phase(F, 0, (const bf16*)(F.ws + WS_PROJR) + MIX, (const bf16*)(F.ws + WS_PROJR) + MIX + 256, PRW, args.in[2], (bf16*)(F.ws + WS_A1));
        if (BOTH(4)) xcd_barrier(bar);
    }
    if (IN(5)) {
        pg8::Gemm g{(const bf16*)(F.ws + WS_A1), (const bf16*)(F.ws + WS_WOUT0), DM, DM, DM, 0, 0};
        pg8::StaticOrder S; S.init(MT, DM, F.G, (int)blockIdx.x);
        EpiR E{args.in[0], args.in[1], (float*)(F.ws + WS_R)};
        pg8::gemm_phase<EpiR, pg8::StaticOrder, true>(F.lds + RING_OFF, g, S, E);
        if (BOTH(5)) xcd_barrier(bar);
    }
    if (IN(6)) {
        ln_phase(F, (const float*)(F.ws + WS_R), args.in[11], args.in[12], (float*)(F.ws + WS_X1), (bf16*)(F.ws + WS_X1B));
        if (BOTH(6)) xcd_barrier(bar);
    }
    if (IN(7)) {
        pg8::Gemm g{(const bf16*)(F.ws + WS_X1B), (const bf16*)(F.ws + WS_WB1), DM, DM, DM, 0, 0};
        pg8::StaticOrder S; S.init(MT, KVW, F.G, (int)blockIdx.x);
        EpiKVQ E{(bf16*)(F.ws + WS_KVP), F.out};
        pg8::gemm_phase<EpiKVQ, pg8::StaticOrder, true>(F.lds + RING_OFF, g, S, E);
        if (BOTH(7)) xcd_barrier(bar);
    }
    if (IN(8)) {
        dil_attn_phase(F, args.in);
        mem_attn_phase(F, 1, (const bf16*)(F.ws + WS_KVP) + 3072, (const bf16*)(F.ws + WS_KVP) + 3328, KVW, args.in[2], (bf16*)(F.ws + WS_A1));
        if (BOTH(8)) xcd_barrier(bar);
    }
    if (IN(9)) { merge_gate_phase(F); if (BOTH(9)) xcd_barrier(bar); }
    if (IN(10)) {
        pg8::Gemm g{(const bf16*)(F.ws + WS_A1), (const bf16*)(F.ws + WS_WOUT1), DM, DM, DM, 0, 0};
        pg8::StaticOrder S; S.init(MT, DM, F.G, (int)blockIdx.x);
        EpiR E{(const float*)(F.ws + WS_X1), (const float*)(F.ws + WS_X1) + (size_t)MP * DM, (float*)(F.ws + WS_R)};
        pg8::gemm_phase<EpiR, pg8::StaticOrder, true>(F.lds + RING_OFF, g, S, E);
        if (BOTH(10)) xcd_barrier(bar);
    }
    if (IN(11)) { ln_phase(F, (const float*)(F.ws + WS_R), args.in[11] + DM, args.in[12] + DM, F.out + O_Y, nullptr); }
#undef IN
#undef BOTH
}

__global__ void cvt_proj0(const bf16* UGH, const bf16* US, const bf16* PROJR, float* PROJ) {
    const size_t i = (size_t)blockIdx.x * blockDim.x + threadIdx.x;
    if (i >= (size_t)MT * INW) return;
    const int row = (int)(i / INW), col = (int)(i % INW);
    bf16 v;
    if (col < MIX) {
        if (row < MP) { const int b = row >> 11, t = row & 2047, g = col >> 4; v = UGH[(size_t)(g * 1024 + b * 128 + (t >> 4)) * UGK + (t & 15) * 16 + (col & 15)]; }
        else v = US[(size_t)(row - MP) * MIX + col];
    } else v = PROJR[(size_t)row * PRW + (col - MIX)];
    PROJ[i] = bf2f(v);
}

__global__ void cvt_bf16_f32(const bf16* src, float* dst, size_t n) {
    const size_t i = (size_t)blockIdx.x * blockDim.x + threadIdx.x;
    if (i < n) dst[i] = bf2f(src[i]);
}
__global__ void cvt_kvp(const bf16* KVP, float* KV, float* PROJ) {
    const size_t i = (size_t)blockIdx.x * blockDim.x + threadIdx.x;
    if (i >= (size_t)MT * KVW) return;
    const size_t row = i / KVW; const int col = (int)(i % KVW);
    const float v = bf2f(KVP[i]);
    if (col < 1536) KV[row * 1536 + col] = v; else PROJ[row * 2048 + (col - 1536)] = v;
}
extern "C" void kernel_launch(void* const* d_in, const int* in_sizes, int n_in, void* d_out, int out_size, void* d_ws, size_t ws_size, hipStream_t stream) {
    static int grid = 0;
    if (grid == 0) {
        int dev = 0, cus = 0, per_cu = 0;
        if (hipGetDevice(&dev) != hipSuccess || hipDeviceGetAttribute(&cus, hipDeviceAttributeMultiprocessorCount, dev) != hipSuccess) { fprintf(stderr, "kernel_launch: device query failed\n"); grid = -1; return; }
        if (hipFuncSetAttribute((const void*)fwd, hipFuncAttributeMaxDynamicSharedMemorySize, LDS_BYTES) != hipSuccess) { fprintf(stderr, "kernel_launch: hipFuncSetAttribute failed\n"); grid = -1; return; }
        if (hipOccupancyMaxActiveBlocksPerMultiprocessor(&per_cu, (const void*)fwd, NWAVES * 64, LDS_BYTES) != hipSuccess || per_cu < 1) { fprintf(stderr, "kernel_launch: occupancy query says %d\n", per_cu); per_cu = 1; }
        (void)hipGetLastError();
        grid = cus * 1;
        if (per_cu != 1) fprintf(stderr, "kernel_launch: note: occupancy query reports %d blocks/CU\n", per_cu);
    }
    if (grid < 0) return;
    hipMemsetAsync((char*)d_ws + WS_CTL, 0, CTL_ZERO_BYTES, stream);
    Args a{};
    for (int i = 0; i < 25; ++i) a.in[i] = (const float*)d_in[i];
    a.out = (float*)d_out; a.ws = (unsigned char*)d_ws; a.ph_lo = 0; a.ph_hi = 12;
    void* kargs[] = {&a};
    hipError_t e = hipLaunchCooperativeKernel((const void*)fwd, dim3(grid), dim3(NWAVES * 64), kargs, LDS_BYTES, stream);
    if (e != hipSuccess) fprintf(stderr, "kernel_launch: cooperative launch failed: %s\n", hipGetErrorString(e));

}
```

Before: 1.336 ms.

## Prefetch attention K/V and scan inputs, rebalance sample tasks, add phase-replay hook

Computes lane and thread IDs from mbcnt instead of keeping them in the frame, and passes the wave index into the GEMM and barrier helpers. Adds software prefetching of K fragments and V tiles in memory attention and of SST rows in the S5 carry scan. Widens the cache copy to per-block unrolled chunks and spreads the S5 sample tasks across the GEMM blocks as well as the idle ones. It also adds a flags field and an optional second launch (REP_LO/REP_HI) that can re-run a range of phases or skip the GLU GEMM, which looks like a timing probe. The changes trade higher register pressure for less load latency.

Result: faster. 1.241 ms (-7.1%).

```diff
diff --git a/kernel.hip b/kernel.hip
--- a/kernel.hip
+++ b/kernel.hip
@@ -21,8 +21,8 @@
 
 struct StaticOrder {
     int nM, nN, nwg, G, c;
-    __device__ void init(int M, int N, int G_, int c_) { nM = M / BM; nN = N / BM; nwg = nM * nN; G = G_; c = c_; }
-    __device__ bool next(int i, Unit& u) const {
+    __device__ __forceinline__ void init(int M, int N, int G_, int c_) { nM = M / BM; nN = N / BM; nwg = nM * nN; G = G_; c = c_; }
+    __device__ __forceinline__ bool next(int i, Unit& u) const {
         const long L = (long)i * G + c; if (L >= nwg) return false;
         int wgid = (int)L; { const int q = nwg / NXCD, r = nwg % NXCD, xcd = wgid % NXCD, off = wgid / NXCD; wgid = (xcd < r ? xcd * (q + 1) : r * (q + 1) + (xcd - r) * q) + off; }
         const int nig = WGM * nN, gid = wgid / nig, fm = gid * WGM, gsz = (nM - fm) < WGM ? (nM - fm) : WGM;
@@ -31,8 +31,8 @@
 };
 struct BatchOrder {
     int nM, nwg, G, c;
-    __device__ void init(int nB, int nM_, int G_, int c_) { nM = nM_; nwg = nB * nM_; G = G_; c = c_; }
-    __device__ bool next(int i, Unit& u) const { const long L = (long)i * G + c; if (L >= nwg) return false; u.gb = (int)L / nM; u.pm = (int)L % nM; u.pn = 0; return true; }
+    __device__ __forceinline__ void init(int nB, int nM_, int G_, int c_) { nM = nM_; nwg = nB * nM_; G = G_; c = c_; }
+    __device__ __forceinline__ bool next(int i, Unit& u) const { const long L = (long)i * G + c; if (L >= nwg) return false; u.gb = (int)L / nM; u.pm = (int)L % nM; u.pn = 0; return true; }
 };
 
 __device__ __forceinline__ unsigned cvt_pk_bf16(float lo, float hi) { unsigned r; asm volatile("v_cvt_pk_bf16_f32 %0, %1, %2" : "=v"(r) : "v"(lo), "v"(hi)); return r; }
@@ -40,8 +40,9 @@
 __device__ __forceinline__ float bf_hi(unsigned w) { return __uint_as_float(w & 0xffff0000u); }
 
 template <class Epi, class Sched, bool ALIGN_EPI>
-__device__ __forceinline__ void gemm_phase(PG8_LAS unsigned char* lds, const Gemm g, const Sched& S, const Epi& E) {
-    const int tid = threadIdx.x, wid = __builtin_amdgcn_readfirstlane(tid >> 6), lane = tid & 63, wr = wid >> 2, wc = wid & 3, fr = lane & 15, fq = lane >> 4;
+__device__ __forceinline__ void gemm_phase(PG8_LAS unsigned char* lds, const Gemm g, const Sched& S, const Epi& E, const int wid  ) {
+    int lane_ = (int)__builtin_amdgcn_mbcnt_hi(~0u, __builtin_amdgcn_mbcnt_lo(~0u, 0u)); asm volatile("" : "+v"(lane_));
+    const int lane = lane_, tid = wid * 64 + lane, wr = wid >> 2, wc = wid & 3, fr = lane & 15, fq = lane >> 4;
     const int K = g.K, nt = K / BK;
     unsigned voffA[2], voffB[2];
 #pragma unroll
@@ -191,6 +192,7 @@
 __device__ __forceinline__ unsigned pk2(float lo, float hi) { return f2bf(lo) | (f2bf(hi) << 16); }
 __device__ __forceinline__ float bf2f(unsigned short h) { return __uint_as_float((unsigned)h << 16); }
 
+__device__ __forceinline__ int lane_id() { int l = (int)__builtin_amdgcn_mbcnt_hi(~0u, __builtin_amdgcn_mbcnt_lo(~0u, 0u)); asm volatile("" : "+v"(l)); return l; }
 #define XB_TMO      128
 #define XB_XCNT(j)  (256  + 64 * (j))
 #define XB_XSUB(j)  (1280 + 64 * (j))
@@ -205,9 +207,9 @@
 #define XB_SPIN(cond, bar) do { unsigned _sp = 0; while (cond) { __builtin_amdgcn_s_sleep(1); \
     if ((++_sp & 255u) == 0u) { if (xb_ld(&(bar)[XB_TMO])) break; if (_sp > XB_SPIN_CAP) { atomicAdd(&(bar)[XB_TMO], 1u); break; } } } } while (0)
 struct XcdBarrier { unsigned* bar; unsigned x; volatile LAS unsigned* st; };
-__device__ __forceinline__ XcdBarrier xcd_barrier_post(unsigned* bar, volatile LAS unsigned* st) {
+__device__ __forceinline__ XcdBarrier xcd_barrier_post(unsigned* bar, volatile LAS unsigned* st, int wave) {
     XcdBarrier b; b.bar = bar; b.x = xb_xcc_id(); b.st = st;
-    if (threadIdx.x == 0) (void)xb_add(&bar[XB_XCNT(b.x)], 1u);
+    if (wave == 0 && lane_id() == 0) (void)xb_add(&bar[XB_XCNT(b.x)], 1u);
     return b;
 }
 __device__ __forceinline__ void xcd_barrier_complete(unsigned* bar, unsigned x, unsigned& nloc, unsigned& nx) {
@@ -223,10 +225,10 @@
     }
     nloc = mine > 0u ? mine : 1u; nx = cnt > 0u ? cnt : 1u;
 }
-__device__ __forceinline__ void xcd_barrier(const XcdBarrier& b) {
+__device__ __forceinline__ void xcd_barrier(const XcdBarrier& b, int wave) {
     asm volatile("s_waitcnt vmcnt(0)" ::: "memory");
     __syncthreads();
-    if (threadIdx.x == 0) {
+    if (wave == 0 && lane_id() == 0) {
         unsigned* bar = b.bar;
         __builtin_amdgcn_s_waitcnt(0);
         unsigned nloc = b.st[0], nx = b.st[1];
@@ -256,7 +258,7 @@
     LAS unsigned char* lds;
     volatile LAS unsigned* MISC;
     gu32* ctl;
-    int tid, lane, wave;
+    int wave;
     int vcu, G;
     unsigned char* ws;
     float* out;
@@ -272,6 +274,7 @@
     return v;
 }
 __device__ __forceinline__ int opaque_i(int x) { asm volatile("" : "+v"(x)); return x; }
+#define TID_OF(F) ((F).wave * 64 + lane_id())
 __device__ __forceinline__ void p0_transpose_item(const float* W, int K, int N, bf16* WT, int row_off, LAS float* scr, int item, int lane) {
     const int nblk = N / 32, kb = item / nblk, nb = item % nblk, k0 = 64 * kb, n0 = 32 * nb;
 #pragma unroll 8
@@ -370,39 +373,46 @@
     }
     __syncthreads();
 }
-__device__ __forceinline__ void copy_cache(const float* buf, float* out, int win, int gthread, int nthreads) {
-    const size_t per_b = (size_t)(win - 4) * 128;
-    const size_t total = per_b * BS;
-    for (size_t i = gthread; i < total; i += nthreads) {
-        const size_t b = i / per_b, r = i % per_b;
-        const f32x4 v = __builtin_nontemporal_load((const f32x4*)buf + b * (size_t)win * 128 + 512 + r);
-        __builtin_nontemporal_store(v, (f32x4*)out + b * (size_t)win * 128 + r);
+template <int UNR>
+__device__ __forceinline__ void copy_cache(const float* buf, float* out, int win, int wg, int nwg, int tid) {
+    const long per_b = (long)(win - 4) * 128;
+    const long ppb = per_b / 512;
+    const long total = ppb * BS;
+    for (long p0 = (long)wg * UNR; p0 < total; p0 += (long)nwg * UNR) {
+        f32x4 v[UNR];
+#pragma unroll
+        for (int u = 0; u < UNR; ++u) { const long p = p0 + u; if (p < total) { const long b = p / ppb, r = (p % ppb) * 512 + tid;
+            v[u] = __builtin_nontemporal_load((const f32x4*)buf + b * (long)win * 128 + 512 + r); } }
+#pragma unroll
+        for (int u = 0; u < UNR; ++u) { const long p = p0 + u; if (p < total) { const long b = p / ppb, r = (p % ppb) * 512 + tid;
+            __builtin_nontemporal_store(v[u], (f32x4*)out + b * (long)win * 128 + r); } }
     }
 }
 __device__ __forceinline__ void p0_prologue(Frame& F, const float* const* in) {
     const int gw = F.vcu * NWAVES + F.wave, NGW = F.G * NWAVES;
+    const int lane = lane_id();
     if (F.vcu < NG)
         s5_tables_group(F.vcu, in[14], in[15], in[16], in[17], in[18], in[19], in[20], in[21], (bf16*)(F.ws + WS_PT), (bf16*)(F.ws + WS_TQ), (float*)(F.ws + WS_TAB),
-                        (LAS float*)(F.lds + RING_OFF), F.tid);
+                        (LAS float*)(F.lds + RING_OFF), TID_OF(F));
     LAS float* scr = (LAS float*)(F.lds + RING_OFF + F.wave * 16384);
     constexpr int I0 = 16 * 64, I1 = 16 * 48, I2 = 16 * 64, I3 = 16 * 32, I4 = 16 * 32, I5 = 12 * 24, I6 = 16 * 16, I7 = 16 * 16;
     constexpr int NITEMS = I0 + I1 + I2 + I3 + I4 + I5 + I6 + I7;
     const float* w_in = in[9]; const float* w_out = in[10]; const float* w_mem = in[13]; const float* w_glu = in[22]; const float* w_kv = in[24];
     for (int it = gw; it < NITEMS; it += NGW) {
         int r = it;
-        if (r < I0) { p0_transpose_item(w_in, 1024, 2048, (bf16*)(F.ws + WS_WIN0), 0, scr, r, F.lane); continue; } r -= I0;
-        if (r < I1) { p0_transpose_item(w_kv, 1024, 1536, (bf16*)(F.ws + WS_WB1), 0, scr, r, F.lane); continue; } r -= I1;
-        if (r < I2) { p0_transpose_item(w_in + (size_t)1024 * 2048, 1024, 2048, (bf16*)(F.ws + WS_WB1), 1536, scr, r, F.lane); continue; } r -= I2;
-        if (r < I3) { p0_transpose_item(w_out, 1024, 1024, (bf16*)(F.ws + WS_WOUT0), 0, scr, r, F.lane); continue; } r -= I3;
-        if (r < I4) { p0_transpose_item(w_out + (size_t)1024 * 1024, 1024, 1024, (bf16*)(F.ws + WS_WOUT1), 0, scr, r, F.lane); continue; } r -= I4;
-        if (r < I5) { p0_transpose_item(w_glu, 768, 768, (bf16*)(F.ws + WS_WGLU), 0, scr, r, F.lane); continue; } r -= I5;
-        if (r < I6) { p0_transpose_item(w_mem, 1024, 512, (bf16*)(F.ws + WS_WMEM), 0, scr, r, F.lane); continue; } r -= I6;
-        p0_transpose_item(w_mem + (size_t)1024 * 512, 1024, 512, (bf16*)(F.ws + WS_WMEM), 512, scr, r, F.lane);
+        if (r < I0) { p0_transpose_item(w_in, 1024, 2048, (bf16*)(F.ws + WS_WIN0), 0, scr, r, lane); continue; } r -= I0;
+        if (r < I1) { p0_transpose_item(w_kv, 1024, 1536, (bf16*)(F.ws + WS_WB1), 0, scr, r, lane); continue; } r -= I1;
+        if (r < I2) { p0_transpose_item(w_in + (size_t)1024 * 2048, 1024, 2048, (bf16*)(F.ws + WS_WB1), 1536, scr, r, lane); continue; } r -= I2;
+        if (r < I3) { p0_transpose_item(w_out, 1024, 1024, (bf16*)(F.ws + WS_WOUT0), 0, scr, r, lane); continue; } r -= I3;
+        if (r < I4) { p0_transpose_item(w_out + (size_t)1024 * 1024, 1024, 1024, (bf16*)(F.ws + WS_WOUT1), 0, scr, r, lane); continue; } r -= I4;
+        if (r < I5) { p0_transpose_item(w_glu, 768, 768, (bf16*)(F.ws + WS_WGLU), 0, scr, r, lane); continue; } r -= I5;
+        if (r < I6) { p0_transpose_item(w_mem, 1024, 512, (bf16*)(F.ws + WS_WMEM), 0, scr, r, lane); continue; } r -= I6;
+        p0_transpose_item(w_mem + (size_t)1024 * 512, 1024, 512, (bf16*)(F.ws + WS_WMEM), 512, scr, r, lane);
     }
     for (int m = gw; m < MT + BP * NMEM; m += NGW) {
-        if (m < MP) row_to_bf16(in[0] + (size_t)m * DM, (bf16*)(F.ws + WS_XB) + (size_t)m * DM, F.lane);
-        else if (m < MT) row_to_bf16(in[1] + (size_t)(m - MP) * DM, (bf16*)(F.ws + WS_XB) + (size_t)m * DM, F.lane);
-        else row_to_bf16(in[8] + (size_t)(m - MT) * DM, (bf16*)(F.ws + WS_MEMB) + (size_t)(m - MT) * DM, F.lane);
+        if (m < MP) row_to_bf16(in[0] + (size_t)m * DM, (bf16*)(F.ws + WS_XB) + (size_t)m * DM, lane);
+        else if (m < MT) row_to_bf16(in[1] + (size_t)(m - MP) * DM, (bf16*)(F.ws + WS_XB) + (size_t)m * DM, lane);
+        else row_to_bf16(in[8] + (size_t)(m - MT) * DM, (bf16*)(F.ws + WS_MEMB) + (size_t)(m - MT) * DM, lane);
     }
 }
 
@@ -474,19 +484,30 @@
             }
     }
 };
-__device__ __forceinline__ void s5_carry_scan(const pg8::Unit& u, const float* SST, bf16* UGH, const float* TAB, float* out, int tid) {
+__device__ __forceinline__ void s5_carry_scan(const pg8::Unit& u, const float* __restrict__ SST, bf16* __restrict__ UGH, const float* __restrict__ TAB, float* __restrict__ out, int tid) {
     if (tid < 128) {
         const int bl = tid >> 6, p = tid & 63, g = u.gb, b = 2 * u.pm + bl;
         const float lr = TAB[TB_L16R + g * 64 + p], li = TAB[TB_L16I + g * 64 + p];
         float hr = 0.f, hi = 0.f;
         const float* s = SST + (size_t)(g * 1024 + b * 128) * 128 + p;
         bf16* h = UGH + (size_t)(g * 1024 + b * 128) * UGK + 256 + p;
-#pragma unroll 8
-        for (int k = 0; k < 128; ++k) {
-            h[(size_t)k * UGK] = (bf16)f2bf(hr); h[(size_t)k * UGK + 64] = (bf16)f2bf(hi);
-            const float sr = s[(size_t)k * 128], si = s[(size_t)k * 128 + 64];
-            const float nr = lr * hr - li * hi + sr, ni = lr * hi + li * hr + si;
-            hr = nr; hi = ni;
+        float cr[16], ci[16], nr_[16], ni_[16];
+#pragma unroll
+        for (int j = 0; j < 16; ++j) { cr[j] = s[(size_t)j * 128]; ci[j] = s[(size_t)j * 128 + 64]; }
+#pragma unroll 1
+        for (int k0 = 0; k0 < 128; k0 += 16) {
+            if (k0 + 16 < 128) {
+#pragma unroll
+                for (int j = 0; j < 16; ++j) { nr_[j] = s[(size_t)(k0 + 16 + j) * 128]; ni_[j] = s[(size_t)(k0 + 16 + j) * 128 + 64]; }
+            }
+#pragma unroll
+            for (int j = 0; j < 16; ++j) {
+                h[(size_t)(k0 + j) * UGK] = (bf16)f2bf(hr); h[(size_t)(k0 + j) * UGK + 64] = (bf16)f2bf(hi);
+                const float nr = lr * hr - li * hi + cr[j], ni = lr * hi + li * hr + ci[j];
+                hr = nr; hi = ni;
+            }
+#pragma unroll
+            for (int j = 0; j < 16; ++j) { cr[j] = nr_[j]; ci[j] = ni_[j]; }
         }
         out[O_SRE_P + (size_t)(b * 48 + g) * 64 + p] = hr; out[O_SIM_P + (size_t)(b * 48 + g) * 64 + p] = hi;
     }
@@ -579,19 +600,6 @@
 
 typedef float f32x16 __attribute__((ext_vector_type(16)));
 typedef short v4i16_t __attribute__((ext_vector_type(4)));
-__device__ __forceinline__ f32x16 qk_tile(const bf16* krow, const bf16x8 (&qf)[4], int hh) {
-    f32x16 acc = {};
-#pragma unroll
-    for (int ks = 0; ks < 4; ++ks) { const bf16x8 kf = *(const bf16x8*)(krow + 16 * ks + 8 * hh); acc = __builtin_amdgcn_mfma_f32_32x32x16_bf16(kf, qf[ks], acc, 0, 0, 0); }
-    return acc;
-}
-template <class VRow> __device__ __forceinline__ void stage_v_tile(LAS unsigned char* vl, const VRow& vrow, int lane) {
-    v4u tmp[4];
-#pragma unroll
-    for (int i = 0; i < 4; ++i) { const int piece = lane + 64 * i, key = piece >> 3, ch = piece & 7; tmp[i] = *(const v4u*)(vrow(key) + ch * 8); }
-#pragma unroll
-    for (int i = 0; i < 4; ++i) { const int piece = lane + 64 * i; *(LAS v4u*)(vl + piece * 16) = tmp[i]; }
-}
 __device__ __forceinline__ void pv_tile(f32x16 (&o)[2], const f32x16& p, const LAS unsigned char* vl, int lane) {
     const int hh = lane >> 5, gq = lane >> 4, q = (lane & 15) >> 2, pp = lane & 3;
     const LAS unsigned char* base = vl + (4 * hh + q) * 128 + (16 * (gq & 1) + 4 * pp) * 2;
@@ -611,34 +619,74 @@
 }
 __device__ __forceinline__ float half_max(float v) { return fmaxf(v, __shfl_xor(v, 32)); }
 __device__ __forceinline__ float half_sum(float v) { return v + __shfl_xor(v, 32); }
+__device__ __forceinline__ void load_kfrag(bf16x8 (&kf)[4], const bf16* krow, int hh) {
+#pragma unroll
+    for (int ks = 0; ks < 4; ++ks) kf[ks] = *(const bf16x8*)(krow + 16 * ks + 8 * hh);
+}
+__device__ __forceinline__ f32x16 qk_mma(const bf16x8 (&kf)[4], const bf16x8 (&qf)[4]) {
+    f32x16 acc = {};
+#pragma unroll
+    for (int ks = 0; ks < 4; ++ks) acc = __builtin_amdgcn_mfma_f32_32x32x16_bf16(kf[ks], qf[ks], acc, 0, 0, 0);
+    return acc;
+}
+template <class VRow> __device__ __forceinline__ void load_v_tile(v4u (&tmp)[4], const VRow& vrow, int lane) {
+#pragma unroll
+    for (int i = 0; i < 4; ++i) { const int piece = lane + 64 * i, key = piece >> 3, ch = piece & 7; tmp[i] = *(const v4u*)(vrow(key) + ch * 8); }
+}
+__device__ __forceinline__ void write_v_tile(LAS unsigned char* vl, const v4u (&tmp)[4], int lane) {
+#pragma unroll
+    for (int i = 0; i < 4; ++i) *(LAS v4u*)(vl + (lane + 64 * i) * 16) = tmp[i];
+}
+__device__ __forceinline__ float red16(float d) { d += __shfl_xor(d, 1); d += __shfl_xor(d, 2); d += __shfl_xor(d, 4); d += __shfl_xor(d, 8); return d; }
+__device__ __forceinline__ float max16(float d) { d = fmaxf(d, __shfl_xor(d, 1)); d = fmaxf(d, __shfl_xor(d, 2)); d = fmaxf(d, __shfl_xor(d, 4)); d = fmaxf(d, __shfl_xor(d, 8)); return d; }
+__device__ __forceinline__ f32x4 bf4_to_f4(v2u w) { return (f32x4){pg8::bf_lo(w.x), pg8::bf_hi(w.x), pg8::bf_lo(w.y), pg8::bf_hi(w.y)}; }
+constexpr int SCP = 264;
 
 __device__ __forceinline__ void mem_attn_prompt_task(int b, int h, int qblk, const bf16* qbase, const bf16* gbase, int qpitch, const bf16* mkv  ,
-                                                     bf16* A1, LAS unsigned char* vl, int lane) {
+                                                     bf16* A1, LAS unsigned char* vl, int lane_in) {
+    const int lane = lane_id(); (void)lane_in;
     const int qi = lane & 31, hh = lane >> 5;
     const size_t qrow = (size_t)b * SEQ + qblk * 32 + qi;
     bf16x8 qf[4];
 #pragma unroll
     for (int ks = 0; ks < 4; ++ks) qf[ks] = *(const bf16x8*)(qbase + qrow * qpitch + h * 64 + 16 * ks + 8 * hh);
+    const bf16* kb = mkv + (size_t)qi * 512 + h * 64;
     float mx = -1e30f;
-#pragma unroll 2
-    for (int kt = 0; kt < 8; ++kt) {
-        const f32x16 st = qk_tile(mkv + (size_t)(kt * 32 + qi) * 512 + h * 64, qf, hh);
-#pragma unroll
-        for (int r = 0; r < 16; ++r) mx = fmaxf(mx, st[r]);
+    {
+        bf16x8 kf[4], kn[4];
+        load_kfrag(kf, kb, hh);
+#pragma unroll 1
+        for (int kt = 0; kt < 8; ++kt) {
+            if (kt + 1 < 8) load_kfrag(kn, kb + (size_t)(kt + 1) * 32 * 512, hh);
+            const f32x16 st = qk_mma(kf, qf);
+#pragma unroll
+            for (int r = 0; r < 16; ++r) mx = fmaxf(mx, st[r]);
+#pragma unroll
+            for (int ks = 0; ks < 4; ++ks) kf[ks] = kn[ks];
+        }
     }
     mx = half_max(mx);
     const float c2 = 0.125f * 1.4426950408889634f;
     float l = 0.f;
     f32x16 o[2] = {};
+    {
+        bf16x8 kf[4], kn[4]; v4u vt[4], vn[4];
+        load_kfrag(kf, kb, hh);
+        load_v_tile(vt, [&](int key) { return mkv + (size_t)key * 512 + 256 + h * 64; }, lane);
 #pragma unroll 1
-    for (int kt = 0; kt < 8; ++kt) {
-        f32x16 st = qk_tile(mkv + (size_t)(kt * 32 + qi) * 512 + h * 64, qf, hh);
-#pragma unroll
-        for (int r = 0; r < 16; ++r) { const float e = __builtin_amdgcn_exp2f((st[r] - mx) * c2); st[r] = e; l += e; }
-        stage_v_tile(vl, [&](int key) { return mkv + (size_t)(kt * 32 + key) * 512 + 256 + h * 64; }, lane);
-        LDS_WAIT();
-        pv_tile(o, st, vl, lane);
-        LDS_WAIT();
+        for (int kt = 0; kt < 8; ++kt) {
+            if (kt + 1 < 8) { load_kfrag(kn, kb + (size_t)(kt + 1) * 32 * 512, hh);
+                              load_v_tile(vn, [&](int key) { return mkv + (size_t)((kt + 1) * 32 + key) * 512 + 256 + h * 64; }, lane); }
+            f32x16 st = qk_mma(kf, qf);
+#pragma unroll
+            for (int r = 0; r < 16; ++r) { const float e = __builtin_amdgcn_exp2f((st[r] - mx) * c2); st[r] = e; l += e; }
+            write_v_tile(vl, vt, lane);
+            LDS_WAIT();
+            pv_tile(o, st, vl, lane);
+            LDS_WAIT();
+#pragma unroll
+            for (int ks = 0; ks < 4; ++ks) { kf[ks] = kn[ks]; vt[ks] = vn[ks]; }
+        }
     }
     l = half_sum(l);
     const float il = 1.f / l;
@@ -655,49 +703,65 @@
         }
     }
 }
-__device__ __forceinline__ void mem_attn_sample_task(int srow, int h, const bf16* qbase, const bf16* gbase, int qpitch, const float* cache_l  ,
-                                                     bf16* A1, LAS float* scr, int lane) {
+__device__ __forceinline__ void mem_attn_sample_wg(int srow, const bf16* qbase, const bf16* gbase, int qpitch, const float* cache_l  ,
+                                                   bf16* A1, LAS float* scs, LAS f32x4* red, int wave) {
+    const int lane = lane_id();
     const size_t row = (size_t)MP + srow;
-    const float* kv = cache_l + (size_t)(srow / TS) * NMEM * 512;
-    LAS float* qs = scr; LAS float* ps = scr + 64;
-    qs[lane] = bf2f(qbase[row * qpitch + h * 64 + lane]);
-    LDS_WAIT();
-    float s[4]; float mx = -1e30f;
-#pragma unroll
-    for (int mm = 0; mm < 4; ++mm) {
-        const float* k = kv + (size_t)(mm * 64 + lane) * 512 + h * 64;
-        float a = 0.f;
-#pragma unroll 4
-        for (int e = 0; e < 64; e += 4) { const f32x4 kk = *(const f32x4*)(k + e); a += qs[e] * kk.x + qs[e + 1] * kk.y + qs[e + 2] * kk.z + qs[e + 3] * kk.w; }
-        s[mm] = a * 0.125f; mx = fmaxf(mx, s[mm]);
-    }
-    mx = wave_max(mx);
+    const float* kvu = cache_l + (size_t)(srow / TS) * NMEM * 512 + (size_t)wave * 512;
+    const int l4 = lane * 4, li = lane & 15;
+    LAS float* sch = scs + (lane >> 4) * SCP;
+    const float c2 = 0.125f * 1.4426950408889634f;
+    f32x4 q4 = bf4_to_f4(*(const v2u*)(qbase + row * qpitch + l4)); q4 = q4 * c2;
+    {
+        f32x4 kk[32];
+#pragma unroll
+        for (int i = 0; i < 32; ++i) kk[i] = *(const f32x4*)(kvu + (size_t)i * 8 * 512 + l4);
+#pragma unroll
+        for (int i = 0; i < 32; ++i) { const float d = red16(q4.x * kk[i].x + q4.y * kk[i].y + q4.z * kk[i].z + q4.w * kk[i].w); if (li == (i & 15)) sch[wave + 8 * i] = d; }
+    }
+    LDS_WAIT(); __syncthreads();
+    float mx = -1e30f;
+#pragma unroll
+    for (int i = 0; i < NMEM / 16; ++i) mx = fmaxf(mx, sch[li + 16 * i]);
+    mx = max16(mx);
     float sum = 0.f;
 #pragma unroll
-    for (int mm = 0; mm < 4; ++mm) { s[mm] = __expf(s[mm] - mx); sum += s[mm]; }
-    sum = wave_sum(sum);
-    const float inv = 1.f / sum;
-#pragma unroll
-    for (int mm = 0; mm < 4; ++mm) ps[mm * 64 + lane] = s[mm] * inv;
-    LDS_WAIT();
-    float o = 0.f;
-#pragma unroll 8
-    for (int m = 0; m < NMEM; ++m) o += ps[m] * kv[(size_t)m * 512 + 256 + h * 64 + lane];
-    const float gate = bf2f(gbase[row * qpitch + h * 64 + lane]);
-    A1[row * DM + MIX + h * 64 + lane] = (bf16)f2bf(o * fast_silu(gate));
-    LDS_WAIT();
-}
-__device__ __forceinline__ void mem_attn_phase(Frame& F, int layer, const bf16* qbase, const bf16* gbase, int qpitch, const float* cache_mem, bf16* A1) {
+    for (int i = 0; i < NMEM / 16; ++i) sum += __builtin_amdgcn_exp2f(sch[li + 16 * i] - mx);
+    sum = red16(sum);
+    f32x4 o4 = {0.f, 0.f, 0.f, 0.f};
+    {
+        f32x4 vv[32];
+#pragma unroll
+        for (int i = 0; i < 32; ++i) vv[i] = *(const f32x4*)(kvu + (size_t)i * 8 * 512 + 256 + l4);
+#pragma unroll
+        for (int i = 0; i < 32; ++i) o4 = o4 + vv[i] * __builtin_amdgcn_exp2f(sch[wave + 8 * i] - mx);
+    }
+    red[wave * 64 + lane] = o4;
+    LDS_WAIT(); __syncthreads();
+    if (wave == 0) {
+        f32x4 o = red[lane];
+#pragma unroll
+        for (int w = 1; w < 8; ++w) o = o + red[w * 64 + lane];
+        const float inv = 1.f / sum;
+        const f32x4 g4 = bf4_to_f4(*(const v2u*)(gbase + row * qpitch + l4));
+        v2u w2; w2.x = pk2(o.x * inv * fast_silu(g4.x), o.y * inv * fast_silu(g4.y)); w2.y = pk2(o.z * inv * fast_silu(g4.z), o.w * inv * fast_silu(g4.w));
+        *(v2u*)(A1 + row * DM + MIX + l4) = w2;
+    }
+    LDS_WAIT(); __syncthreads();
+}
+__device__ __forceinline__ void mem_attn_phase(Frame& F, int flags, int layer, const bf16* qbase, const bf16* gbase, int qpitch, const float* cache_mem, bf16* A1) {
+    LDS_WAIT(); __syncthreads();
+    if (!(flags & 2))
+    for (int srow = F.vcu; srow < MS; srow += F.G)
+        mem_attn_sample_wg(srow, qbase, gbase, qpitch, cache_mem + (size_t)layer * BS * NMEM * 512, A1, (LAS float*)(F.lds + RING_OFF), (LAS f32x4*)(F.lds + RING_OFF + 8192), F.wave);
     const int gw = F.vcu * NWAVES + F.wave, NGW = F.G * NWAVES;
-    const int lane = opaque_i(F.lane);
     LAS unsigned char* wl = F.lds + RING_OFF + F.wave * 16384;
     const bf16* mkvb = (const bf16*)(F.ws + WS_MKVB) + (size_t)layer * BP * NMEM * 512;
     constexpr int NT_P = BP * 4 * (SEQ / 32);
-    constexpr int NT_S = MS * 4;
-    for (int t = gw; t < NT_P + NT_S; t += NGW) {
-        if (t < NT_P) { const int qblk = t % (SEQ / 32), bh = t / (SEQ / 32), h = bh & 3, b = bh >> 2;
-            mem_attn_prompt_task(b, h, qblk, qbase, gbase, qpitch, mkvb + (size_t)b * NMEM * 512, A1, wl, lane); }
-        else { const int ts = t - NT_P; mem_attn_sample_task(ts >> 2, ts & 3, qbase, gbase, qpitch, cache_mem + (size_t)layer * BS * NMEM * 512, A1, (LAS float*)(wl + 8192), lane); }
+    if (!(flags & 4))
+    for (int tp = gw; tp < NT_P; tp += NGW) {
+        const int qblk = tp % (SEQ / 32), bh = tp / (SEQ / 32), h = bh & 3, b = bh >> 2;
+        mem_attn_prompt_task(b, h, qblk, qbase, gbase, qpitch, mkvb + (size_t)b * NMEM * 512, A1, wl, 0);
     }
 }
 struct EpiR {
@@ -724,7 +788,7 @@
 };
 __device__ __forceinline__ void ln_phase(Frame& F, const float* R, const float* gam, const float* bet, float* o32, bf16* ob) {
     const int gw = F.vcu * NWAVES + F.wave, NGW = F.G * NWAVES;
-    const int lane_ = opaque_i(F.lane);
+    const int lane_ = lane_id();
     f32x4 gv[4], bv[4];
 #pragma unroll
     for (int j = 0; j < 4; ++j) { gv[j] = *((const f32x4*)gam + lane_ + 64 * j); bv[j] = *((const f32x4*)bet + lane_ + 64 * j); }
@@ -777,7 +841,8 @@
             }
     }
 };
-__device__ __forceinline__ void dil_attn_prompt_task(int b, int h, int x, const bf16* KVP, bf16* ATT, float* LSE, LAS unsigned char* vl, int lane) {
+__device__ __forceinline__ void dil_attn_prompt_task(int b, int h, int x, const bf16* KVP, bf16* ATT, float* LSE, LAS unsigned char* vl, int lane_in) {
+    const int lane = lane_id(); (void)lane_in;
     const int qi = lane & 31, hh = lane >> 5, g = h >> 2;
     const int dil = g == 0 ? 1 : (g == 1 ? 4 : 16), nb = (SEQ / 32) / dil;
     const int r = x / nb, i0 = (x % nb) * 32;
@@ -789,38 +854,50 @@
 #pragma unroll
     for (int ks = 0; ks < 4; ++ks) qf[ks] = *(const bf16x8*)(base + qrow + 1536 + 16 * ks + 8 * hh);
     const int kt0 = i0 >= 128 ? 0 : (128 - i0) / 32;
+    const int ik0 = i0 - 128 + qi;
     float mx = -1e30f;
+    {
+        bf16x8 kf[4], kn[4];
+        load_kfrag(kf, base + (size_t)(r + dil * (ik0 + 32 * kt0)) * KVW, hh);
 #pragma unroll 1
-    for (int kt = kt0; kt < 5; ++kt) {
-        int ik = i0 - 128 + 32 * kt + qi; ik = ik < 0 ? 0 : ik;
-        const f32x16 st = qk_tile(base + (size_t)(r + dil * ik) * KVW, qf, hh);
-#pragma unroll
-        for (int rr = 0; rr < 16; ++rr) {
-            const int kk = (rr & 3) + 8 * (rr >> 2) + 4 * hh, m = qi + 128 - 32 * kt - kk;
-            const bool ok = m >= 0 && m <= 128 && (i0 - 128 + 32 * kt + kk) >= 0;
-            const float s2 = st[rr] * c2 - slope2 * (float)m;
-            mx = ok ? fmaxf(mx, s2) : mx;
+        for (int kt = kt0; kt < 5; ++kt) {
+            if (kt + 1 < 5) load_kfrag(kn, base + (size_t)(r + dil * (ik0 + 32 * (kt + 1))) * KVW, hh);
+            const f32x16 st = qk_mma(kf, qf);
+#pragma unroll
+            for (int rr = 0; rr < 16; ++rr) {
+                const int kk = (rr & 3) + 8 * (rr >> 2) + 4 * hh, m = qi + 128 - 32 * kt - kk;
+                const float s2 = st[rr] * c2 - slope2 * (float)m;
+                mx = (m >= 0 && m <= 128) ? fmaxf(mx, s2) : mx;
+            }
+#pragma unroll
+            for (int ks = 0; ks < 4; ++ks) kf[ks] = kn[ks];
         }
     }
     mx = half_max(mx);
     float l = 0.f;
     f32x16 o[2] = {};
+    {
+        bf16x8 kf[4], kn[4]; v4u vt[4], vn[4];
+        load_kfrag(kf, base + (size_t)(r + dil * (ik0 + 32 * kt0)) * KVW, hh);
+        { const int ikb = i0 - 128 + 32 * kt0; load_v_tile(vt, [&](int key) { return base + (size_t)(r + dil * (ikb + key)) * KVW + 768; }, lane); }
 #pragma unroll 1
-    for (int kt = kt0; kt < 5; ++kt) {
-        int ik = i0 - 128 + 32 * kt + qi; ik = ik < 0 ? 0 : ik;
-        f32x16 st = qk_tile(base + (size_t)(r + dil * ik) * KVW, qf, hh);
-#pragma unroll
-        for (int rr = 0; rr < 16; ++rr) {
-            const int kk = (rr & 3) + 8 * (rr >> 2) + 4 * hh, m = qi + 128 - 32 * kt - kk;
-            const bool ok = m >= 0 && m <= 128 && (i0 - 128 + 32 * kt + kk) >= 0;
-            const float e = ok ? __builtin_amdgcn_exp2f(st[rr] * c2 - slope2 * (float)m - mx) : 0.f;
-            st[rr] = e; l += e;
-        }
-        const int ikb = i0 - 128 + 32 * kt;
-        stage_v_tile(vl, [&](int key) { int i = ikb + key; i = i < 0 ? 0 : i; return base + (size_t)(r + dil * i) * KVW + 768; }, lane);
-        LDS_WAIT();
-        pv_tile(o, st, vl, lane);
-        LDS_WAIT();
+        for (int kt = kt0; kt < 5; ++kt) {
+            if (kt + 1 < 5) { load_kfrag(kn, base + (size_t)(r + dil * (ik0 + 32 * (kt + 1))) * KVW, hh);
+                              const int ikb = i0 - 128 + 32 * (kt + 1); load_v_tile(vn, [&](int key) { return base + (size_t)(r + dil * (ikb + key)) * KVW + 768; }, lane); }
+            f32x16 st = qk_mma(kf, qf);
+#pragma unroll
+            for (int rr = 0; rr < 16; ++rr) {
+                const int kk = (rr & 3) + 8 * (rr >> 2) + 4 * hh, m = qi + 128 - 32 * kt - kk;
+                const float e = (m >= 0 && m <= 128) ? __builtin_amdgcn_exp2f(st[rr] * c2 - slope2 * (float)m - mx) : 0.f;
+                st[rr] = e; l += e;
+            }
+            write_v_tile(vl, vt, lane);
+            LDS_WAIT();
+            pv_tile(o, st, vl, lane);
+            LDS_WAIT();
+#pragma unroll
+            for (int ks = 0; ks < 4; ++ks) { kf[ks] = kn[ks]; vt[ks] = vn[ks]; }
+        }
     }
     l = half_sum(l);
     const float il = 1.f / l;
@@ -834,70 +911,97 @@
         for (int db = 0; db < 2; ++db) ATT[row * MIX + h * 64 + db * 32 + qi] = (bf16)f2bf(o[db][rr] * ilq);
     }
 }
-__device__ __forceinline__ void dil_attn_sample_task(int srow, int h, const bf16* KVP, const float* buf1, const float* buf4, const float* buf16, bf16* ATT, float* LSE, LAS float* scr, int lane) {
-    const int g = h >> 2, hq = h & 3;
-    const int dil = g == 0 ? 1 : (g == 1 ? 4 : 16), Lb = g == 0 ? 128 : (g == 1 ? 512 : 2048);
-    const float* buf = g == 0 ? buf1 : (g == 1 ? buf4 : buf16);
-    const float slope = __builtin_amdgcn_exp2f(-8.0f * (float)(h + 1) / 12.0f);
-    const int b = srow >> 2, t = srow & 3;
+__device__ __forceinline__ void dil_attn_sample_wg(int srow, const bf16* KVP, const float* buf1, const float* buf4, const float* buf16, bf16* A1, LAS float* scs, LAS f32x4* red, LAS float* msc, int wave) {
+    const int lane = lane_id();
+    const int b = srow >> 2, t = srow & 3, li = lane & 15, j = lane >> 4, l4 = lane * 4;
     const size_t row = (size_t)MP + srow;
-    LAS float* qs = scr; LAS float* ps = scr + 64;
-    qs[lane] = bf2f(KVP[row * KVW + 1536 + h * 64 + lane]);
-    LDS_WAIT();
-    float s[3]; float mx = -1e30f;
-#pragma unroll
-    for (int mm = 0; mm < 3; ++mm) {
-        const int m = mm * 64 + lane;
-        s[mm] = -1e30f;
-        if (m <= 128) {
-            const int idx = Lb + t - m * dil;
-            float a = 0.f;
-            if (idx < Lb) { const float* kp = buf + ((size_t)b * Lb + idx) * 512 + hq * 64;
-#pragma unroll 4
-                for (int e = 0; e < 64; e += 4) { const f32x4 kk = *(const f32x4*)(kp + e); a += qs[e] * kk.x + qs[e + 1] * kk.y + qs[e + 2] * kk.z + qs[e + 3] * kk.w; } }
-            else { const bf16* kp = KVP + ((size_t)MP + b * 4 + (idx - Lb)) * KVW + h * 64;
-#pragma unroll 4
-                for (int e = 0; e < 64; e += 2) { const unsigned w = *(const unsigned*)(kp + e); a += qs[e] * pg8::bf_lo(w) + qs[e + 1] * pg8::bf_hi(w); } }
-            s[mm] = a * 0.125f - slope * (float)(m * dil);
-        }
-        mx = fmaxf(mx, s[mm]);
-    }
-    mx = wave_max(mx);
-    float sum = 0.f;
-#pragma unroll
-    for (int mm = 0; mm < 3; ++mm) { const int m = mm * 64 + lane; s[mm] = m <= 128 ? __expf(s[mm] - mx) : 0.f; sum += s[mm]; }
-    sum = wave_sum(sum);
-    const float inv = 1.f / sum;
-#pragma unroll
-    for (int mm = 0; mm < 3; ++mm) { const int m = mm * 64 + lane; if (m <= 128) ps[m] = s[mm] * inv; }
-    LDS_WAIT();
-    float o = 0.f;
-#pragma unroll 4
-    for (int m = 0; m <= 128; ++m) {
-        const int idx = Lb + t - m * dil;
-        const float v = idx < Lb ? buf[((size_t)b * Lb + idx) * 512 + 256 + hq * 64 + lane] : bf2f(KVP[((size_t)MP + b * 4 + (idx - Lb)) * KVW + 768 + h * 64 + lane]);
-        o += ps[m] * v;
-    }
-    ATT[row * MIX + h * 64 + lane] = (bf16)f2bf(o);
-    if (lane == 0) LSE[row * NH + h] = (mx + __logf(sum)) * 1.4426950408889634f;
-    LDS_WAIT();
-}
-__device__ __forceinline__ void dil_attn_phase(Frame& F, const float* const* in) {
+    LAS float* sch = scs + j * SCP;
+    const float c2 = 0.125f * 1.4426950408889634f;
+#pragma unroll 1
+    for (int g = 0; g < 3; ++g) {
+        const int dil = g == 0 ? 1 : (g == 1 ? 4 : 16), Lb = g == 0 ? 128 : (g == 1 ? 512 : 2048);
+        const float* buf = (g == 0 ? buf1 : (g == 1 ? buf4 : buf16)) + (size_t)b * Lb * 512;
+        const float slope2 = __builtin_amdgcn_exp2f(-8.0f * (float)(4 * g + j + 1) / 12.0f) * (float)dil * 1.4426950408889634f;
+        f32x4 q4 = bf4_to_f4(*(const v2u*)(KVP + row * KVW + 1536 + g * 256 + l4)); q4 = q4 * c2;
+        const int mnew = g == 0 ? t + 1 : 1;
+        const bf16* knew = KVP + ((size_t)MP + b * 4) * KVW + g * 256 + l4;
+        if (wave == 0)
+            for (int m = 0; m < mnew; ++m) {
+                const f32x4 kk = bf4_to_f4(*(const v2u*)(knew + (size_t)(t - m * dil) * KVW));
+                const float d = red16(q4.x * kk.x + q4.y * kk.y + q4.z * kk.z + q4.w * kk.w);
+                if (li == 0) sch[m] = d - slope2 * (float)m;
+            }
+        {
+            f32x4 kk[16];
+#pragma unroll
+            for (int i = 0; i < 16; ++i) { int m = mnew + wave + 8 * i; m = m <= 128 ? m : 128; kk[i] = *(const f32x4*)(buf + (size_t)(Lb + t - m * dil) * 512 + l4); }
+#pragma unroll
+            for (int i = 0; i < 16; ++i) { const int m = mnew + wave + 8 * i; const float d = red16(q4.x * kk[i].x + q4.y * kk[i].y + q4.z * kk[i].z + q4.w * kk[i].w);
+                if (li == i && m <= 128) sch[m] = d - slope2 * (float)m; }
+        }
+        LDS_WAIT(); __syncthreads();
+        float mx = -1e30f;
+        for (int m = li; m <= 128; m += 16) mx = fmaxf(mx, sch[m]);
+        mx = max16(mx);
+        float sum = 0.f;
+        for (int m = li; m <= 128; m += 16) sum += __builtin_amdgcn_exp2f(sch[m] - mx);
+        sum = red16(sum);
+        f32x4 o4 = {0.f, 0.f, 0.f, 0.f};
+        if (wave == 0)
+            for (int m = 0; m < mnew; ++m) o4 = o4 + bf4_to_f4(*(const v2u*)(knew + (size_t)(t - m * dil) * KVW + 768)) * __builtin_amdgcn_exp2f(sch[m] - mx);
+        {
+            f32x4 vv[16];
+#pragma unroll
+            for (int i = 0; i < 16; ++i) { int m = mnew + wave + 8 * i; m = m <= 128 ? m : 128; vv[i] = *(const f32x4*)(buf + (size_t)(Lb + t - m * dil) * 512 + 256 + l4); }
+#pragma unroll
+            for (int i = 0; i < 16; ++i) { const int m = mnew + wave + 8 * i; const float pw = m <= 128 ? __builtin_amdgcn_exp2f(sch[m <= 128 ? m : 128] - mx) : 0.f; o4 = o4 + vv[i] * pw; }
+        }
+        red[wave * 64 + lane] = o4;
+        LDS_WAIT(); __syncthreads();
+        if (wave == 0) {
+            f32x4 o = red[lane];
+#pragma unroll
+            for (int w = 1; w < 8; ++w) o = o + red[w * 64 + lane];
+            o = o * (1.f / sum);
+            msc[(g * 5 + 0) * 64 + lane] = o.x; msc[(g * 5 + 1) * 64 + lane] = o.y; msc[(g * 5 + 2) * 64 + lane] = o.z; msc[(g * 5 + 3) * 64 + lane] = o.w;
+            msc[(g * 5 + 4) * 64 + lane] = mx + __builtin_amdgcn_logf(sum);
+        }
+        LDS_WAIT(); __syncthreads();
+    }
+    if (wave == 0) {
+        f32x4 og[3]; float lse[3];
+#pragma unroll
+        for (int g = 0; g < 3; ++g) { og[g] = (f32x4){msc[(g * 5 + 0) * 64 + lane], msc[(g * 5 + 1) * 64 + lane], msc[(g * 5 + 2) * 64 + lane], msc[(g * 5 + 3) * 64 + lane]}; lse[g] = msc[(g * 5 + 4) * 64 + lane]; }
+        const float M = fmaxf(lse[0], fmaxf(lse[1], lse[2]));
+        const float e0 = __builtin_amdgcn_exp2f(lse[0] - M), e1 = __builtin_amdgcn_exp2f(lse[1] - M), e2 = __builtin_amdgcn_exp2f(lse[2] - M);
+        const float iden = 1.f / (e0 + e1 + e2);
+        const float wg[3] = {e0 * iden, e1 * iden, e2 * iden};
+#pragma unroll
+        for (int g = 0; g < 3; ++g) {
+            const f32x4 g4 = bf4_to_f4(*(const v2u*)(KVP + row * KVW + 2304 + g * 256 + l4));
+            const f32x4 v = og[g] * wg[g];
+            v2u w; w.x = pk2(v.x * fast_silu(g4.x), v.y * fast_silu(g4.y)); w.y = pk2(v.z * fast_silu(g4.z), v.w * fast_silu(g4.w));
+            *(v2u*)(A1 + row * DM + g * 256 + l4) = w;
+        }
+    }
+    LDS_WAIT(); __syncthreads();
+}
+__device__ __forceinline__ void dil_attn_phase(Frame& F, int flags, const float* const* in) {
+    const bf16* KVP = (const bf16*)(F.ws + WS_KVP); bf16* ATT = (bf16*)(F.ws + WS_ATT); float* LSE = (float*)(F.ws + WS_LSE);
+    LDS_WAIT(); __syncthreads();
+    if (!(flags & 8))
+    for (int srow = F.vcu; srow < MS; srow += F.G)
+        dil_attn_sample_wg(srow, KVP, in[5], in[6], in[7], (bf16*)(F.ws + WS_A1), (LAS float*)(F.lds + RING_OFF), (LAS f32x4*)(F.lds + RING_OFF + 8192), (LAS float*)(F.lds + RING_OFF + 16384), F.wave);
     const int gw = F.vcu * NWAVES + F.wave, NGW = F.G * NWAVES;
-    const int lane = opaque_i(F.lane);
     LAS unsigned char* wl = F.lds + RING_OFF + F.wave * 16384;
-    const bf16* KVP = (const bf16*)(F.ws + WS_KVP); bf16* ATT = (bf16*)(F.ws + WS_ATT); float* LSE = (float*)(F.ws + WS_LSE);
     constexpr int NT_P = BP * NH * (SEQ / 32);
-    constexpr int NT_S = MS * NH;
-    for (int t = gw; t < NT_P + NT_S; t += NGW) {
-        if (t < NT_P) { const int x = t % (SEQ / 32), bh = t / (SEQ / 32), h = bh % NH, b = bh / NH; dil_attn_prompt_task(b, h, x, KVP, ATT, LSE, wl, lane); }
-        else { const int ts = t - NT_P; dil_attn_sample_task(ts / NH, ts % NH, KVP, in[5], in[6], in[7], ATT, LSE, (LAS float*)(wl + 8192), lane); }
-    }
+    if (!(flags & 16))
+    for (int tp = gw; tp < NT_P; tp += NGW) { const int x = tp % (SEQ / 32), bh = tp / (SEQ / 32), h = bh % NH, b = bh / NH; dil_attn_prompt_task(b, h, x, KVP, ATT, LSE, wl, 0); }
 }
 __device__ __forceinline__ void merge_gate_phase(Frame& F) {
     const bf16* KVP = (const bf16*)(F.ws + WS_KVP); const bf16* ATT = (const bf16*)(F.ws + WS_ATT); const float* LSE = (const float*)(F.ws + WS_LSE); bf16* A1 = (bf16*)(F.ws + WS_A1);
-    const size_t gt = (size_t)F.vcu * NWAVES * 64 + opaque_i(F.tid), nth = (size_t)F.G * NWAVES * 64;
-    for (size_t i = gt; i < (size_t)MT * (MIX / 8); i += nth) {
+    const size_t gt = (size_t)F.vcu * NWAVES * 64 + TID_OF(F), nth = (size_t)F.G * NWAVES * 64;
+    for (size_t i = gt; i < (size_t)MP * (MIX / 8); i += nth) {
         const size_t row = i / (MIX / 8); const int c = (int)(i % (MIX / 8)) * 8, h = c >> 6, j = h & 3;
         const float l0 = LSE[row * NH + j], l1 = LSE[row * NH + 4 + j], l2 = LSE[row * NH + 8 + j];
         const float mx = fmaxf(l0, fmaxf(l1, l2));
@@ -912,100 +1016,114 @@
         *(v4u*)(A1 + row * DM + c) = o;
     }
 }
-struct Args { const float* in[25]; float* out; unsigned char* ws; int ph_lo, ph_hi; };
+#ifndef REP_LO
+#define REP_LO 4
+#define REP_HI 5
+#endif
+#ifndef REP_FLAGS
+#define REP_FLAGS 6
+#endif
+struct Args { const float* in[25]; float* out; unsigned char* ws; int ph_lo, ph_hi, flags, pad; };
 __global__ void __launch_bounds__(NWAVES * 64, 2) fwd(Args args) {
     extern __shared__ __attribute__((aligned(16))) unsigned char lds[];
     Frame F;
     F.lds = (LAS unsigned char*)lds;
     F.MISC = (volatile LAS unsigned*)(F.lds + MISC_OFF);
-    F.tid = threadIdx.x; F.lane = F.tid & 63; F.wave = __builtin_amdgcn_readfirstlane(F.tid >> 6);
+    F.wave = __builtin_amdgcn_readfirstlane((int)threadIdx.x >> 6);
     F.G = gridDim.x; { const int bx = blockIdx.x; F.vcu = (F.G % 8 == 0) ? (bx % 8) * (F.G / 8) + bx / 8 : bx; }
     F.ws = args.ws; F.out = args.out;
     F.ctl = (gu32*)(F.ws + WS_CTL);
-    for (int u = F.tid; u < (LDS_BYTES - LDSCTL_OFF) / 4; u += NWAVES * 64) ((LAS unsigned*)(F.lds + LDSCTL_OFF))[u] = 0u;
+    for (int u = TID_OF(F); u < (LDS_BYTES - LDSCTL_OFF) / 4; u += NWAVES * 64) ((LAS unsigned*)(F.lds + LDSCTL_OFF))[u] = 0u;
     __syncthreads();
-    XcdBarrier bar = xcd_barrier_post((unsigned*)(F.ctl + CW_BAR), F.MISC + 8);
+    XcdBarrier bar = xcd_barrier_post((unsigned*)(F.ctl + CW_BAR), F.MISC + 8, F.wave);
     const int lo = args.ph_lo, hi = args.ph_hi;
 #define IN(k) (lo <= (k) && (k) < hi)
 #define BOTH(k) (IN(k) && IN((k) + 1))
     if (IN(0)) { p0_prologue(F, args.in);
-        { const int gt = F.vcu * NWAVES * 64 + F.tid, nth = F.G * NWAVES * 64;
-          copy_cache(args.in[5], F.out + O_D1S, 128, gt, nth); copy_cache(args.in[6], F.out + O_D4S, 512, gt, nth); copy_cache(args.in[7], F.out + O_D16S, 2048, gt, nth); }
- if (BOTH(0)) xcd_barrier(bar); }
+        { const int tid_ = TID_OF(F);
+          copy_cache<8>(args.in[5], F.out + O_D1S, 128, F.vcu, F.G, tid_); copy_cache<8>(args.in[6], F.out + O_D4S, 512, F.vcu, F.G, tid_); copy_cache<8>(args.in[7], F.out + O_D16S, 2048, F.vcu, F.G, tid_); }
+ if (BOTH(0)) xcd_barrier(bar, F.wave); }
     if (IN(1)) {
         {
             pg8::Gemm g{(const bf16*)(F.ws + WS_XB), (const bf16*)(F.ws + WS_WIN0), 1024, 1024, 1024, 0, 0};
             pg8::StaticOrder S; S.init(MT, INW, F.G, (int)blockIdx.x);
             EpiProj0 E{(bf16*)(F.ws + WS_UGH), (bf16*)(F.ws + WS_US), (bf16*)(F.ws + WS_PROJR)};
-            pg8::gemm_phase<EpiProj0, pg8::StaticOrder, true>(F.lds + RING_OFF, g, S, E);
+            pg8::gemm_phase<EpiProj0, pg8::StaticOrder, true>(F.lds + RING_OFF, g, S, E, F.wave);
         }
         {
             pg8::Gemm g{(const bf16*)(F.ws + WS_MEMB), (const bf16*)(F.ws + WS_WMEM), 1024, 1024, 1024, 0, 0};
             pg8::StaticOrder S; S.init(BP * NMEM, 1024, F.G, (int)((blockIdx.x + 192u) % (unsigned)F.G));
             EpiMemKV E{F.out, (bf16*)(F.ws + WS_MKVB)};
-            pg8::gemm_phase<EpiMemKV, pg8::StaticOrder, true>(F.lds + RING_OFF, g, S, E);
-        }
-        if (BOTH(1)) xcd_barrier(bar);
+            pg8::gemm_phase<EpiMemKV, pg8::StaticOrder, true>(F.lds + RING_OFF, g, S, E, F.wave);
+        }
+        if (BOTH(1)) xcd_barrier(bar, F.wave);
     }
     if (IN(2)) {
         pg8::Gemm g{(const bf16*)(F.ws + WS_UGH), (const bf16*)(F.ws + WS_PT), UGK, 256, 256, (size_t)1024 * UGK, (size_t)256 * 256};
         pg8::BatchOrder S; S.init(NG, 4, F.G, (int)blockIdx.x);
         EpiS E{(float*)(F.ws + WS_SST)};
-        pg8::gemm_phase<EpiS, pg8::BatchOrder, true>(F.lds + RING_OFF, g, S, E);
-        if (BOTH(2)) xcd_barrier(bar);
+        pg8::gemm_phase<EpiS, pg8::BatchOrder, true>(F.lds + RING_OFF, g, S, E, F.wave);
+        if (BOTH(2)) xcd_barrier(bar, F.wave);
     }
     if (IN(3)) {
         pg8::Gemm g{(const bf16*)(F.ws + WS_UGH), (const bf16*)(F.ws + WS_TQ), UGK, UGK, UGK, (size_t)1024 * UGK, (size_t)256 * UGK};
         pg8::BatchOrder S; S.init(NG, 4, F.G, (int)blockIdx.x);
-        { pg8::Unit u; for (int i = 0; S.next(i, u); ++i) s5_carry_scan(u, (const float*)(F.ws + WS_SST), (bf16*)(F.ws + WS_UGH), (const float*)(F.ws + WS_TAB), F.out, F.tid); }
+        { pg8::Unit u; for (int i = 0; S.next(i, u); ++i) s5_carry_scan(u, (const float*)(F.ws + WS_SST), (bf16*)(F.ws + WS_UGH), (const float*)(F.ws + WS_TAB), F.out, TID_OF(F)); }
         VM_WAIT(); __syncthreads();
         EpiY E{(bf16*)(F.ws + WS_Y)};
-        pg8::gemm_phase<EpiY, pg8::BatchOrder, true>(F.lds + RING_OFF, g, S, E);
-        if ((int)blockIdx.x >= NG * 4) {
-            const int nw = (F.G - NG * 4) * NWAVES;
-            for (int task = ((int)blockIdx.x - NG * 4) * NWAVES + F.wave; task < BS * NG; task += nw)
-                s5_sample_task(task / NG, task % NG, args.in, (const float*)(F.ws + WS_TAB), (const bf16*)(F.ws + WS_US), (bf16*)(F.ws + WS_Y), F.out, F.lane);
-        }
-        if (BOTH(3)) xcd_barrier(bar);
+        pg8::gemm_phase<EpiY, pg8::BatchOrder, true>(F.lds + RING_OFF, g, S, E, F.wave);
+        {
+            const int lane = lane_id();
+            const float* TAB = (const float*)(F.ws + WS_TAB);
+            if ((int)blockIdx.x >= NG * 4) {
+                const int nw = (F.G - NG * 4) * NWAVES;
+                for (int task = ((int)blockIdx.x - NG * 4) * NWAVES + F.wave; task < 4096; task += nw)
+                    s5_sample_task(task / NG, task % NG, args.in, TAB, (const bf16*)(F.ws + WS_US), (bf16*)(F.ws + WS_Y), F.out, lane);
+            } else {
+                for (int task = 4096 + (int)blockIdx.x * NWAVES + F.wave; task < BS * NG; task += NG * 4 * NWAVES)
+                    s5_sample_task(task / NG, task % NG, args.in, TAB, (const bf16*)(F.ws + WS_US), (bf16*)(F.ws + WS_Y), F.out, lane);
+            }
+        }
+        if (BOTH(3)) xcd_barrier(bar, F.wave);
     }
     if (IN(4)) {
         pg8::Gemm g{(const bf16*)(F.ws + WS_Y), (const bf16*)(F.ws + WS_WGLU), MIX, MIX, MIX, 0, 0};
         pg8::StaticOrder S; S.init(MT, MIX, F.G, (int)blockIdx.x);
         EpiGlu E{(const bf16*)(F.ws + WS_Y), (const bf16*)(F.ws + WS_PROJR), args.in[23], (bf16*)(F.ws + WS_A1)};
-        pg8::gemm_phase<EpiGlu, pg8::StaticOrder, true>(F.lds + RING_OFF, g, S, E);
-        mem_attn_phase(F, 0, (const bf16*)(F.ws + WS_PROJR) + MIX, (const bf16*)(F.ws + WS_PROJR) + MIX + 256, PRW, args.in[2], (bf16*)(F.ws + WS_A1));
-        if (BOTH(4)) xcd_barrier(bar);
+        if (!(args.flags & 1)) pg8::gemm_phase<EpiGlu, pg8::StaticOrder, true>(F.lds + RING_OFF, g, S, E, F.wave);
+        mem_attn_phase(F, args.flags, 0, (const bf16*)(F.ws + WS_PROJR) + MIX, (const bf16*)(F.ws + WS_PROJR) + MIX + 256, PRW, args.in[2], (bf16*)(F.ws + WS_A1));
+        if (BOTH(4)) xcd_barrier(bar, F.wave);
     }
     if (IN(5)) {
         pg8::Gemm g{(const bf16*)(F.ws + WS_A1), (const bf16*)(F.ws + WS_WOUT0), DM, DM, DM, 0, 0};
         pg8::StaticOrder S; S.init(MT, DM, F.G, (int)blockIdx.x);
         EpiR E{args.in[0], args.in[1], (float*)(F.ws + WS_R)};
-        pg8::gemm_phase<EpiR, pg8::StaticOrder, true>(F.lds + RING_OFF, g, S, E);
-        if (BOTH(5)) xcd_barrier(bar);
+        pg8::gemm_phase<EpiR, pg8::StaticOrder, true>(F.lds + RING_OFF, g, S, E, F.wave);
+        if (BOTH(5)) xcd_barrier(bar, F.wave);
     }
     if (IN(6)) {
         ln_phase(F, (const float*)(F.ws + WS_R), args.in[11], args.in[12], (float*)(F.ws + WS_X1), (bf16*)(F.ws + WS_X1B));
-        if (BOTH(6)) xcd_barrier(bar);
+        if (BOTH(6)) xcd_barrier(bar, F.wave);
     }
     if (IN(7)) {
         pg8::Gemm g{(const bf16*)(F.ws + WS_X1B), (const bf16*)(F.ws + WS_WB1), DM, DM, DM, 0, 0};
         pg8::StaticOrder S; S.init(MT, KVW, F.G, (int)blockIdx.x);
         EpiKVQ E{(bf16*)(F.ws + WS_KVP), F.out};
-        pg8::gemm_phase<EpiKVQ, pg8::StaticOrder, true>(F.lds + RING_OFF, g, S, E);
-        if (BOTH(7)) xcd_barrier(bar);
+        pg8::gemm_phase<EpiKVQ, pg8::StaticOrder, true>(F.lds + RING_OFF, g, S, E, F.wave);
+        if (BOTH(7)) xcd_barrier(bar, F.wave);
     }
     if (IN(8)) {
-        dil_attn_phase(F, args.in);
-        mem_attn_phase(F, 1, (const bf16*)(F.ws + WS_KVP) + 3072, (const bf16*)(F.ws + WS_KVP) + 3328, KVW, args.in[2], (bf16*)(F.ws + WS_A1));
-        if (BOTH(8)) xcd_barrier(bar);
-    }
-    if (IN(9)) { merge_gate_phase(F); if (BOTH(9)) xcd_barrier(bar); }
+        dil_attn_phase(F, args.flags, args.in);
+        mem_attn_phase(F, args.flags, 1, (const bf16*)(F.ws + WS_KVP) + 3072, (const bf16*)(F.ws + WS_KVP) + 3328, KVW, args.in[2], (bf16*)(F.ws + WS_A1));
+        if (BOTH(8)) xcd_barrier(bar, F.wave);
+    }
+    if (IN(9)) { merge_gate_phase(F); if (BOTH(9)) xcd_barrier(bar, F.wave); }
     if (IN(10)) {
         pg8::Gemm g{(const bf16*)(F.ws + WS_A1), (const bf16*)(F.ws + WS_WOUT1), DM, DM, DM, 0, 0};
         pg8::StaticOrder S; S.init(MT, DM, F.G, (int)blockIdx.x);
         EpiR E{(const float*)(F.ws + WS_X1), (const float*)(F.ws + WS_X1) + (size_t)MP * DM, (float*)(F.ws + WS_R)};
-        pg8::gemm_phase<EpiR, pg8::StaticOrder, true>(F.lds + RING_OFF, g, S, E);
-        if (BOTH(10)) xcd_barrier(bar);
+        pg8::gemm_phase<EpiR, pg8::StaticOrder, true>(F.lds + RING_OFF, g, S, E, F.wave);
+        if (BOTH(10)) xcd_barrier(bar, F.wave);
     }
     if (IN(11)) { ln_phase(F, (const float*)(F.ws + WS_R), args.in[11] + DM, args.in[12] + DM, F.out + O_Y, nullptr); }
 #undef IN
@@ -1054,5 +1172,10 @@
     void* kargs[] = {&a};
     hipError_t e = hipLaunchCooperativeKernel((const void*)fwd, dim3(grid), dim3(NWAVES * 64), kargs, LDS_BYTES, stream);
     if (e != hipSuccess) fprintf(stderr, "kernel_launch: cooperative launch failed: %s\n", hipGetErrorString(e));
-
-}
+#if REP_HI > REP_LO
+    hipMemsetAsync((char*)d_ws + WS_CTL, 0, CTL_ZERO_BYTES, stream);
+    Args a2 = a; a2.ph_lo = REP_LO; a2.ph_hi = REP_HI; a2.flags = REP_FLAGS; void* kargs2[] = {&a2};
+    hipLaunchCooperativeKernel((const void*)fwd, dim3(grid), dim3(NWAVES * 64), kargs2, LDS_BYTES, stream);
+#endif
+
+}
```
